# Kernel tuning notes

Measured on AMD Instinct MI355X. Metric: run time of the kernel, lower is better.

Reference implementation:

```python
"""Two-layer hybrid decoder trunk (interleaved + parallel head groups).

Layer 0 (even): RMSNorm -> one combined input projection partitioned into
  gated linear attention (GLA, chunked) heads and forgetting-attention (FoX) heads
  -> concat -> one output projection -> residual; RMSNorm -> SwiGLU -> residual.
Layer 1 (odd): RMSNorm -> one combined input projection partitioned into
  Griffin RG-LRU channel blocks (short conv + real-gated recurrence, GeLU gate branch)
  and stick-breaking attention heads -> concat -> one output projection -> residual;
  RMSNorm -> SwiGLU -> residual.
Final RMSNorm.
Input x: (BATCH, SEQ, D_MODEL) float32. Output: (BATCH, SEQ, D_MODEL).
No positional encoding anywhere: order enters only through causal decays / recurrence.
"""
import jax, jax.numpy as jnp
from jax import lax
import numpy as np

D_MODEL = 4096
BATCH = 4
SEQ = 2048
DEPTH = 2

MIX_WIDTH = D_MODEL
EPS = 1e-6
Q_BLOCK = 128
GLA_HEADS = 4
GLA_DK = D_MODEL // 16
GLA_DV = D_MODEL // 8
GLA_QK = GLA_HEADS * GLA_DK
GLA_V = GLA_HEADS * GLA_DV
GLA_GATE_RANK = 16
GLA_GATE_TAU = 16.0
GLA_CHUNK = 64
FOX_HEAD_DIM = 128
FOX_W = MIX_WIDTH // 2
FOX_HEADS = FOX_W // FOX_HEAD_DIM
RG_WIDTH = MIX_WIDTH // 2
RG_BLOCK = 256
RG_BLOCKS = RG_WIDTH // RG_BLOCK
RG_CONV = 4
RG_C = 8.0
SB_HEAD_DIM = 128
SB_W = MIX_WIDTH // 2
SB_HEADS = SB_W // SB_HEAD_DIM
D_FF = -(-8 * D_MODEL // (3 * 256)) * 256
N_EVEN = (DEPTH + 1) // 2
N_ODD = DEPTH // 2
AB_SIZES = (GLA_QK, GLA_QK, GLA_V, GLA_V, GLA_GATE_RANK, FOX_W, FOX_W, FOX_W, FOX_HEADS)
CD_SIZES = (RG_WIDTH, RG_WIDTH, SB_W, SB_W, SB_W)
AB_IN = sum(AB_SIZES)
CD_IN = sum(CD_SIZES)
AB_OUT = GLA_V + FOX_W
CD_OUT = RG_WIDTH + SB_W


def rmsnorm(x, g):
    xf = x.astype(jnp.float32)
    y = xf * lax.rsqrt(jnp.mean(xf * xf, axis=-1, keepdims=True) + EPS)
    return (y * g.astype(jnp.float32)).astype(x.dtype)


def split_cols(t, sizes):
    idx = [int(v) for v in np.cumsum(sizes)[:-1]]
    return jnp.split(t, idx, axis=-1)


def gla_chunked(q, k, v, log_a):
    B, S, H, K = q.shape
    V = v.shape[-1]
    n = S // GLA_CHUNK

    def to_chunks(t):
        return t.reshape(B, n, GLA_CHUNK, H, t.shape[-1]).transpose(1, 0, 3, 2, 4).astype(jnp.float32)

    qc, kc, vc, ac = to_chunks(q), to_chunks(k), to_chunks(v), to_chunks(log_a)
    bc = jnp.cumsum(ac, axis=-2)
    causal = jnp.tril(jnp.ones((GLA_CHUNK, GLA_CHUNK), bool))

    def step(state, inp):
        qi, ki, vi, bi = inp
        inter = jnp.einsum('bhtk,bhkv->bhtv', qi * jnp.exp(bi), state)
        diff = bi[:, :, :, None, :] - bi[:, :, None, :, :]
        decay = jnp.exp(jnp.where(causal[:, :, None], diff, -jnp.inf))
        scores = jnp.einsum('bhtk,bhsk,bhtsk->bhts', qi, ki, decay)
        intra = jnp.einsum('bhts,bhsv->bhtv', scores, vi)
        b_last = bi[:, :, -1:, :]
        k_dec = ki * jnp.exp(b_last - bi)
        state = jnp.exp(b_last[:, :, 0, :])[..., None] * state + jnp.einsum('bhsk,bhsv->bhkv', k_dec, vi)
        return state, inter + intra

    state0 = jnp.zeros((B, H, K, V), jnp.float32)
    _, out = lax.scan(step, state0, (qc, kc, vc, bc))
    return out.transpose(1, 0, 3, 2, 4).reshape(B, S, H, V)


def forgetting_attention(q, k, v, log_f):
    B, S, H, Dh = q.shape
    n = S // Q_BLOCK
    c = jnp.cumsum(log_f.astype(jnp.float32), axis=1).transpose(0, 2, 1)
    qb = q.reshape(B, n, Q_BLOCK, H, Dh).transpose(1, 0, 2, 3, 4)
    cb = c.reshape(B, H, n, Q_BLOCK).transpose(2, 0, 1, 3)
    pos_k = jnp.arange(S)
    scale = Dh ** -0.5

    def block(args):
        qi, ci, i = args
        pos_q = i * Q_BLOCK + jnp.arange(Q_BLOCK)
        logits = (jnp.einsum('bqhd,bkhd->bhqk', qi, k).astype(jnp.float32) * scale
                  + ci[:, :, :, None] - c[:, :, None, :])
        logits = jnp.where(pos_k[None, :] <= pos_q[:, None], logits, -jnp.inf)
        p = jax.nn.softmax(logits, axis=-1)
        return jnp.einsum('bhqk,bkhd->bqhd', p.astype(v.dtype), v)

    out = lax.map(block, (qb, cb, jnp.arange(n)))
    return out.transpose(1, 0, 2, 3, 4).reshape(B, S, H, Dh)


def stick_breaking_attention(q, k, v):
    B, S, H, Dh = q.shape
    n = S // Q_BLOCK
    qb = q.reshape(B, n, Q_BLOCK, H, Dh).transpose(1, 0, 2, 3, 4)
    pos_k = jnp.arange(S)
    scale = Dh ** -0.5

    def block(args):
        qi, i = args
        pos_q = i * Q_BLOCK + jnp.arange(Q_BLOCK)
        mask = (pos_k[None, :] < pos_q[:, None])[None, None]
        z = jnp.einsum('bqhd,bkhd->bhqk', qi, k).astype(jnp.float32) * scale
        log_beta = jax.nn.log_sigmoid(z)
        log_1m = jnp.where(mask, jax.nn.log_sigmoid(-z), 0.0)
        suffix = lax.cumsum(log_1m, axis=3, reverse=True) - log_1m
        a = jnp.where(mask, jnp.exp(log_beta + suffix), 0.0)
        return jnp.einsum('bhqk,bkhd->bqhd', a.astype(v.dtype), v)

    out = lax.map(block, (qb, jnp.arange(n)))
    return out.transpose(1, 0, 2, 3, 4).reshape(B, S, H, Dh)


def rg_lru_branch(xb, conv_w, conv_b, w_x, b_x, w_a, b_a, lam):
    B, S, W = xb.shape
    xc = lax.conv_general_dilated(xb, conv_w[:, None, :].astype(xb.dtype), window_strides=(1,),
                                  padding=[(RG_CONV - 1, 0)], dimension_numbers=('NWC', 'WIO', 'NWC'),
                                  feature_group_count=W) + conv_b
    xg = xc.reshape(B, S, RG_BLOCKS, RG_BLOCK)
    gate_x = jax.nn.sigmoid(jnp.einsum('bsgi,gij->bsgj', xg, w_x).reshape(B, S, W) + b_x)
    gate_a = jax.nn.sigmoid(jnp.einsum('bsgi,gij->bsgj', xg, w_a).reshape(B, S, W) + b_a)
    log_a = -RG_C * gate_a.astype(jnp.float32) * jax.nn.softplus(-lam.astype(jnp.float32))
    a = jnp.exp(log_a)
    u = jnp.sqrt(-jnp.expm1(2.0 * log_a)) * (gate_x * xc).astype(jnp.float32)

    def combine(left, right):
        a_l, b_l = left
        a_r, b_r = right
        return a_l * a_r, a_r * b_l + b_r

    _, h = lax.associative_scan(combine, (a, u), axis=1)
    return h.astype(xb.dtype)


def even_mixer(u, w_in, gla_w_gate_up, gla_b_gate, gla_norm, fox_b_f, w_out):
    B, S, _ = u.shape
    proj = u @ w_in
    gq, gk, gv, gg, glr, fq, fk, fv, ff = split_cols(proj, AB_SIZES)
    gq = gq.reshape(B, S, GLA_HEADS, GLA_DK) * (GLA_DK ** -0.5)
    gk = gk.reshape(B, S, GLA_HEADS, GLA_DK)
    gv = gv.reshape(B, S, GLA_HEADS, GLA_DV)
    log_alpha = jax.nn.log_sigmoid((glr @ gla_w_gate_up + gla_b_gate).astype(jnp.float32)) / GLA_GATE_TAU
    log_alpha = log_alpha.reshape(B, S, GLA_HEADS, GLA_DK)
    o_gla = gla_chunked(gq, gk, gv, log_alpha).astype(u.dtype)
    o_gla = rmsnorm(o_gla, gla_norm) * jax.nn.silu(gg.reshape(B, S, GLA_HEADS, GLA_DV))
    o_gla = o_gla.reshape(B, S, GLA_V)
    fq = fq.reshape(B, S, FOX_HEADS, FOX_HEAD_DIM)
    fk = fk.reshape(B, S, FOX_HEADS, FOX_HEAD_DIM)
    fv = fv.reshape(B, S, FOX_HEADS, FOX_HEAD_DIM)
    log_f = jax.nn.log_sigmoid((ff + fox_b_f).astype(jnp.float32))
    o_fox = forgetting_attention(fq, fk, fv, log_f).reshape(B, S, FOX_W)
    return jnp.concatenate([o_gla, o_fox], axis=-1) @ w_out


def odd_mixer(u, w_in, conv_w, conv_b, w_x, b_x, w_a, b_a, lam, w_out):
    B, S, _ = u.shape
    proj = u @ w_in
    ry, rx, sq, sk, sv = split_cols(proj, CD_SIZES)
    o_rg = rg_lru_branch(rx, conv_w, conv_b, w_x, b_x, w_a, b_a, lam) * jax.nn.gelu(ry)
    sq = sq.reshape(B, S, SB_HEADS, SB_HEAD_DIM)
    sk = sk.reshape(B, S, SB_HEADS, SB_HEAD_DIM)
    sv = sv.reshape(B, S, SB_HEADS, SB_HEAD_DIM)
    o_sb = stick_breaking_attention(sq, sk, sv).reshape(B, S, SB_W)
    return jnp.concatenate([o_rg, o_sb], axis=-1) @ w_out


def swiglu(u, w_gate, w_up, w_down):
    return (jax.nn.silu(u @ w_gate) * (u @ w_up)) @ w_down


def setup_inputs(seed: int = 0) -> dict:
    key = jax.random.key(seed)
    ks = jax.random.split(key, 24)
    f32 = jnp.float32

    def nrm(k, shape, fan_in):
        return jax.random.normal(k, shape, f32) * (fan_in ** -0.5)

    def gain(k, shape):
        return 1.0 + 0.02 * jax.random.normal(k, shape, f32)

    def small(k, shape):
        return 0.01 * jax.random.normal(k, shape, f32)

    u = jax.random.uniform(ks[21], (N_ODD, RG_WIDTH), f32, minval=0.9, maxval=0.999)
    p = u ** (1.0 / RG_C)
    rg_lambda = jnp.log(p) - jnp.log1p(-p)
    return {
        'x': jax.random.normal(ks[0], (BATCH, SEQ, D_MODEL), f32),
        'norm_mix': gain(ks[1], (DEPTH, D_MODEL)),
        'norm_ffn': gain(ks[2], (DEPTH, D_MODEL)),
        'ffn_w_gate': nrm(ks[3], (DEPTH, D_MODEL, D_FF), D_MODEL),
        'ffn_w_up': nrm(ks[4], (DEPTH, D_MODEL, D_FF), D_MODEL),
        'ffn_w_down': nrm(ks[5], (DEPTH, D_FF, D_MODEL), D_FF),
        'ab_w_in': nrm(ks[6], (N_EVEN, D_MODEL, AB_IN), D_MODEL),
        'gla_w_gate_up': nrm(ks[7], (N_EVEN, GLA_GATE_RANK, GLA_QK), GLA_GATE_RANK),
        'gla_b_gate': small(ks[8], (N_EVEN, GLA_QK)),
        'gla_norm': gain(ks[9], (N_EVEN, GLA_DV)),
        'fox_b_f': 3.0 + 0.5 * jax.random.normal(ks[10], (N_EVEN, FOX_HEADS), f32),
        'ab_w_out': nrm(ks[11], (N_EVEN, AB_OUT, D_MODEL), AB_OUT),
        'cd_w_in': nrm(ks[12], (N_ODD, D_MODEL, CD_IN), D_MODEL),
        'rg_conv_w': nrm(ks[13], (N_ODD, RG_CONV, RG_WIDTH), RG_CONV),
        'rg_conv_b': small(ks[14], (N_ODD, RG_WIDTH)),
        'rg_w_x': nrm(ks[15], (N_ODD, RG_BLOCKS, RG_BLOCK, RG_BLOCK), RG_BLOCK),
        'rg_b_x': small(ks[16], (N_ODD, RG_WIDTH)),
        'rg_w_a': nrm(ks[17], (N_ODD, RG_BLOCKS, RG_BLOCK, RG_BLOCK), RG_BLOCK),
        'rg_b_a': small(ks[18], (N_ODD, RG_WIDTH)),
        'rg_lambda': rg_lambda,
        'cd_w_out': nrm(ks[19], (N_ODD, CD_OUT, D_MODEL), CD_OUT),
        'final_norm': gain(ks[20], (D_MODEL,)),
    }


def reference(x, norm_mix, norm_ffn, ffn_w_gate, ffn_w_up, ffn_w_down, ab_w_in, gla_w_gate_up,
              gla_b_gate, gla_norm, fox_b_f, ab_w_out, cd_w_in, rg_conv_w, rg_conv_b, rg_w_x,
              rg_b_x, rg_w_a, rg_b_a, rg_lambda, cd_w_out, final_norm):
    h = x
    for layer in range(DEPTH):
        i = layer // 2
        u = rmsnorm(h, norm_mix[layer])
        if layer % 2 == 0:
            h = h + even_mixer(u, ab_w_in[i], gla_w_gate_up[i], gla_b_gate[i], gla_norm[i],
                               fox_b_f[i], ab_w_out[i])
        else:
            h = h + odd_mixer(u, cd_w_in[i], rg_conv_w[i], rg_conv_b[i], rg_w_x[i], rg_b_x[i],
                              rg_w_a[i], rg_b_a[i], rg_lambda[i], cd_w_out[i])
        u = rmsnorm(h, norm_ffn[layer])
        h = h + swiglu(u, ffn_w_gate[layer], ffn_w_up[layer], ffn_w_down[layer])
    return rmsnorm(h, final_norm)
```

## Files before the change

kernel.hip:

```cpp
#include <hip/hip_runtime.h>
#include <cstdio>
#include <cstdint>

#define LAS __attribute__((address_space(3)))
#define GAS __attribute__((address_space(1)))
typedef unsigned short bf16_t;
typedef short bf16x8 __attribute__((ext_vector_type(8)));
typedef short s16x4 __attribute__((ext_vector_type(4)));
typedef float f32x4 __attribute__((ext_vector_type(4)));
typedef float f32x2 __attribute__((ext_vector_type(2)));
typedef float f32x16 __attribute__((ext_vector_type(16)));
typedef unsigned u32x4 __attribute__((ext_vector_type(4)));
typedef unsigned u32x2 __attribute__((ext_vector_type(2)));

constexpr int DM = 4096, NB = 4, SEQ = 2048, MTOK = NB * SEQ;
constexpr int DFF = 11008;
constexpr int AB_MAIN = 12288;
constexpr int AB_IN = 12320, CD_IN = 10240;
constexpr int PJ_GQ = 0, PJ_GK = 1024, PJ_GV = 2048, PJ_GG = 4096, PJ_FQ = 6144, PJ_FK = 8192, PJ_FV = 10240;
constexpr int PJ_RY = 0, PJ_RX = 2048, PJ_SQ = 4096, PJ_SK = 6144, PJ_SV = 8192;
constexpr float EPS = 1e-6f;

__device__ __forceinline__ unsigned cvt_pk_bf16(float lo, float hi) { unsigned r; asm volatile("v_cvt_pk_bf16_f32 %0, %1, %2" : "=v"(r) : "v"(lo), "v"(hi)); return r; }
__device__ __forceinline__ float bf2f(bf16_t v) { return __uint_as_float(((unsigned)v) << 16); }
__device__ __forceinline__ float bflo(unsigned w) { return __uint_as_float(w << 16); }
__device__ __forceinline__ float bfhi(unsigned w) { return __uint_as_float(w & 0xffff0000u); }
__device__ __forceinline__ bf16_t f2bf(float f) { return (bf16_t)(cvt_pk_bf16(f, 0.f) & 0xffffu); }
__device__ __forceinline__ int crow(int r, int hi) { return (r & 3) + 8 * (r >> 2) + 4 * hi; }
__device__ __forceinline__ bf16x8 pack8(float a0, float a1, float a2, float a3, float a4, float a5, float a6, float a7) {
    u32x4 w = {cvt_pk_bf16(a0, a1), cvt_pk_bf16(a2, a3), cvt_pk_bf16(a4, a5), cvt_pk_bf16(a6, a7)}; return __builtin_bit_cast(bf16x8, w); }
__device__ __forceinline__ float wave_sum(float v) {
#pragma unroll
    for (int o = 1; o < 64; o <<= 1) v += __shfl_xor(v, o);
    return v; }
__device__ __forceinline__ float log_sigmoid_acc(float x) { return fminf(x, 0.f) - log1pf(expf(-fabsf(x))); }
#define LDS_WAIT() asm volatile("s_waitcnt lgkmcnt(0)" ::: "memory")
#define VM_WAIT() asm volatile("s_waitcnt vmcnt(0)" ::: "memory")
#define MFMA32(a, b, c) __builtin_amdgcn_mfma_f32_32x32x16_bf16((a), (b), (c), 0, 0, 0)
typedef LAS const char* lds_cptr;
__device__ __forceinline__ s16x4 vtr(lds_cptr p) { return __builtin_bit_cast(s16x4, __builtin_amdgcn_ds_read_tr16_b64_v4i16((LAS s16x4*)p)); }
__device__ __forceinline__ bf16x8 cat4(s16x4 lo, s16x4 hi) { bf16x8 r; r[0] = lo[0]; r[1] = lo[1]; r[2] = lo[2]; r[3] = lo[3]; r[4] = hi[0]; r[5] = hi[1]; r[6] = hi[2]; r[7] = hi[3]; return r; }

namespace pg8 {
#define PG8_LAS __attribute__((address_space(3)))
typedef unsigned short bf16_t;
typedef short bf16x8 __attribute__((ext_vector_type(8)));
typedef float f32x4 __attribute__((ext_vector_type(4)));
typedef unsigned u32x4 __attribute__((ext_vector_type(4)));
constexpr int BM = 256, BK = 64, HALF = 128, HTB = HALF * BK * 2  , STAGE_BYTES = 8 * HTB, NXCD = 8, WGM = 8;

__host__ __device__ __forceinline__ int lds_byte(int r, int c) { const int st = (r >> 4) * 2 + (c >> 5), rr = r & 15, cc = c & 31, ob = rr * 64 + cc * 2; return st * 1024 + (ob ^ (((ob >> 9) & 1) << 5)); }
__host__ __device__ __forceinline__ void stage_rc(int b, int& R, int& C) { const int st = b / 1024, sb = b % 1024, swz = sb ^ (((sb >> 9) & 1) << 5); R = (st >> 1) * 16 + swz / 64; C = (st & 1) * 32 + (swz % 64) / 2; }
__host__ __device__ __forceinline__ int perm32(int rho) { const int n = rho >> 4, i = rho & 15; return 8 * (i >> 2) + 4 * n + (i & 3); }

struct Unit { int pm, pn; };
struct Gemm { const bf16_t* A; const bf16_t* Bt; int M, N, K; };

struct StaticOrder {
    int nM, nN, nwg, G, c;
    __host__ __device__ void init(int M, int N, int G_, int c_) { nM = M / BM; nN = N / BM; nwg = nM * nN; G = G_; c = c_; }
    __host__ __device__ bool next(int i, Unit& u) const {
        const long L = (long)i * G + c; if (L >= nwg) return false;
        int wgid = (int)L; { const int q = nwg / NXCD, r = nwg % NXCD, xcd = wgid % NXCD, off = wgid / NXCD; wgid = (xcd < r ? xcd * (q + 1) : r * (q + 1) + (xcd - r) * q) + off; }
        const int nig = WGM * nN, gid = wgid / nig, fm = gid * WGM, gsz = (nM - fm) < WGM ? (nM - fm) : WGM;
        u.pm = fm + ((wgid % nig) % gsz); u.pn = (wgid % nig) / gsz; return true;
    }
    __device__ __forceinline__ void a_ready(const Unit&) const {}
    __device__ __forceinline__ void done(const Unit&) const {}
};
__device__ __forceinline__ unsigned cvt_pk_bf16(float lo, float hi) { unsigned r; asm volatile("v_cvt_pk_bf16_f32 %0, %1, %2" : "=v"(r) : "v"(lo), "v"(hi)); return r; }

struct EpiBf16 {
    static constexpr bool PERM = true, AFTER_DRAIN = false;
    bf16_t* O; int ldc;
    __device__ __forceinline__ void operator()(const f32x4 (&acc)[2][2][4][2], const Unit& u, int wr, int wc, int fr, int fq) const {
        const int row0 = u.pm * BM + wr * 64 + fr, col0 = u.pn * BM + wc * 32 + 8 * fq;
#pragma unroll
        for (int ai = 0; ai < 2; ++ai)
#pragma unroll
            for (int m = 0; m < 4; ++m) { bf16_t* rowp = O + (size_t)(row0 + ai * HALF + m * 16) * ldc + col0;
#pragma unroll
                for (int bj = 0; bj < 2; ++bj) { const f32x4 v0 = acc[ai][bj][m][0], v1 = acc[ai][bj][m][1];
                    u32x4 w; w.x = cvt_pk_bf16(v0[0], v0[1]); w.y = cvt_pk_bf16(v0[2], v0[3]); w.z = cvt_pk_bf16(v1[0], v1[1]); w.w = cvt_pk_bf16(v1[2], v1[3]);
                    *(u32x4*)(rowp + bj * HALF) = w; } }
    }
};
struct EpiRes {
    static constexpr bool PERM = false, AFTER_DRAIN = false;
    const float* base; float* out; int ldc;
    __device__ __forceinline__ void operator()(const f32x4 (&acc)[2][2][4][2], const Unit& u, int wr, int wc, int fr, int fq) const {
        const int row0 = u.pm * BM + wr * 64 + fr, col0 = u.pn * BM + wc * 32 + 4 * fq;
#pragma unroll
        for (int ai = 0; ai < 2; ++ai)
#pragma unroll
            for (int m = 0; m < 4; ++m) { const size_t off = (size_t)(row0 + ai * HALF + m * 16) * ldc + col0;
#pragma unroll
                for (int bj = 0; bj < 2; ++bj)
#pragma unroll
                    for (int n = 0; n < 2; ++n) { const f32x4 bs = *(const f32x4*)(base + off + bj * HALF + n * 16); *(f32x4*)(out + off + bj * HALF + n * 16) = bs + acc[ai][bj][m][n]; }
                asm volatile("" ::: "memory"); }
    }
};
struct EpiSwiGLU {
    static constexpr bool PERM = true, AFTER_DRAIN = false;
    bf16_t* O; int ldc;
    __device__ __forceinline__ void operator()(const f32x4 (&acc)[2][2][4][2], const Unit& u, int wr, int wc, int fr, int fq) const {
        const int row0 = u.pm * BM + wr * 64 + fr, col0 = u.pn * HALF + wc * 32 + 8 * fq;
#pragma unroll
        for (int ai = 0; ai < 2; ++ai)
#pragma unroll
            for (int m = 0; m < 4; ++m) { bf16_t* rowp = O + (size_t)(row0 + ai * HALF + m * 16) * ldc + col0; float a[8];
#pragma unroll
                for (int n = 0; n < 2; ++n)
#pragma unroll
                    for (int i = 0; i < 4; ++i) { const float g = acc[ai][0][m][n][i], up = acc[ai][1][m][n][i]; a[4 * n + i] = g * up * __builtin_amdgcn_rcpf(1.0f + __expf(-g)); }
                u32x4 w; w.x = cvt_pk_bf16(a[0], a[1]); w.y = cvt_pk_bf16(a[2], a[3]); w.z = cvt_pk_bf16(a[4], a[5]); w.w = cvt_pk_bf16(a[6], a[7]);
                *(u32x4*)rowp = w; }
    }
};

template <class Epi, class Sched, bool ALIGN_EPI = false, bool SP2 = false>
__device__ __forceinline__ void gemm_phase(PG8_LAS unsigned char* lds, const Gemm g, const Sched& S, const Epi& E) {
    const int tid = threadIdx.x, wid = __builtin_amdgcn_readfirstlane(tid >> 6), lane = tid & 63, wr = wid >> 2, wc = wid & 3, fr = lane & 15, fq = lane >> 4;
    const int K = g.K, nt = K / BK;
    unsigned voffA[2], voffB[2];
#pragma unroll
    for (int i = 0; i < 2; ++i) { int R, C; stage_rc(tid * 16 + i * 8192, R, C); const int Rb = Epi::PERM ? ((R & ~31) + perm32(R & 31)) : R;
        voffA[i] = (unsigned)(R * K + C) * 2u; voffB[i] = (unsigned)(Rb * K + C) * 2u; }
    const size_t kstep = (size_t)(BK * 2);
    const size_t hstep = (size_t)HALF * K * 2;
    const size_t tstep = 2 * hstep;
    const unsigned ldsw = (unsigned)wid * 1024u;
    const int aoff = lds_byte(wr * 64 + fr, fq * 8), boff = lds_byte(wc * 32 + fr, fq * 8);
#define PG8_SA(b, h) (((b) * 2 + (h)) * HTB)
#define PG8_SB(b, h) ((4 + (b) * 2 + (h)) * HTB)
#define PG8_STAGE(bufoff, gbase, voff) do { _Pragma("unroll") for (int _i = 0; _i < 2; ++_i) \
        __builtin_amdgcn_global_load_lds((const unsigned*)((const char*)(gbase) + (voff)[_i]), (PG8_LAS unsigned*)(lds + (bufoff) + ldsw + _i * 8192), 16, 0, 0); } while (0)
#define PG8_LDA(dst, b, h) do { _Pragma("unroll") for (int m = 0; m < 4; ++m) _Pragma("unroll") for (int k = 0; k < 2; ++k) dst[m][k] = *(const PG8_LAS bf16x8*)(lds + PG8_SA(b, h) + aoff + m * 2048 + k * 1024); } while (0)
#define PG8_LDB(dst, b, h) do { _Pragma("unroll") for (int n = 0; n < 2; ++n) _Pragma("unroll") for (int k = 0; k < 2; ++k) dst[n][k] = *(const PG8_LAS bf16x8*)(lds + PG8_SB(b, h) + boff + n * 2048 + k * 1024); } while (0)
#define PG8_MMA(ai, bj, At, Bt) do { __builtin_amdgcn_s_setprio(1); _Pragma("unroll") for (int m = 0; m < 4; ++m) _Pragma("unroll") for (int n = 0; n < 2; ++n) _Pragma("unroll") for (int k = 0; k < 2; ++k) \
        acc[ai][bj][m][n] = __builtin_amdgcn_mfma_f32_16x16x32_bf16(Bt[n][k], At[m][k], acc[ai][bj][m][n], 0, 0, 0); __builtin_amdgcn_s_setprio(0); } while (0)
#define PG8_WAIT_V(n) asm volatile("s_waitcnt vmcnt(" #n ")" ::: "memory")
#define PG8_WAIT_L(n) asm volatile("s_waitcnt lgkmcnt(" #n ")" ::: "memory")
#define PG8_BAR __builtin_amdgcn_s_barrier()
#define PG8_SCHED __builtin_amdgcn_sched_barrier(0)
    Unit cur, nxt; int ui = 0;
    if (!S.next(0, cur)) return;
    f32x4 acc[2][2][4][2];
#pragma unroll
    for (int a = 0; a < 2; ++a)
#pragma unroll
        for (int b = 0; b < 2; ++b)
#pragma unroll
            for (int m = 0; m < 4; ++m)
#pragma unroll
                for (int n = 0; n < 2; ++n) acc[a][b][m][n] = (f32x4){0.f, 0.f, 0.f, 0.f};
    bf16x8 At[4][2], B0[2][2], B1[2][2];
    const char* cA = (const char*)g.A + (size_t)cur.pm * tstep; const char* cB = (const char*)g.Bt + (size_t)cur.pn * tstep;
    S.a_ready(cur);
    if constexpr (SP2) {
        PG8_STAGE(PG8_SB(0, 0), cB, voffB); PG8_STAGE(PG8_SB(0, 1), cB + hstep, voffB); PG8_STAGE(PG8_SA(0, 0), cA, voffA); PG8_STAGE(PG8_SA(0, 1), cA + hstep, voffA);
        if (wr == 1) PG8_BAR;
        PG8_WAIT_V(2); PG8_BAR;
        PG8_STAGE(PG8_SB(1, 0), cB + kstep, voffB); PG8_STAGE(PG8_SA(1, 0), cA + kstep, voffA); PG8_STAGE(PG8_SB(1, 1), cB + hstep + kstep, voffB);
        PG8_WAIT_V(6); PG8_BAR;
    } else {
        PG8_STAGE(PG8_SB(0, 0), cB, voffB); PG8_STAGE(PG8_SA(0, 0), cA, voffA); PG8_STAGE(PG8_SB(0, 1), cB + hstep, voffB); PG8_STAGE(PG8_SA(0, 1), cA + hstep, voffA);
        if (wr == 1) PG8_BAR;
        PG8_WAIT_V(4); PG8_BAR;
        PG8_STAGE(PG8_SB(1, 0), cB + kstep, voffB); PG8_STAGE(PG8_SA(1, 0), cA + kstep, voffA); PG8_STAGE(PG8_SB(1, 1), cB + hstep + kstep, voffB);
        PG8_WAIT_V(6); PG8_BAR;
    }
    for (;;) {
        const bool has_next = S.next(ui + 1, nxt);
        const char* nA = has_next ? (const char*)g.A + (size_t)nxt.pm * tstep : cA; const char* nB = has_next ? (const char*)g.Bt + (size_t)nxt.pn * tstep : cB;
        for (int t = 0; t < nt; t += 2) {
            const bool last = (t == nt - 2);
            const char* a1 = cA + (size_t)(t + 1) * kstep;
            const char* a2 = last ? nA : cA + (size_t)(t + 2) * kstep; const char* b2 = last ? nB : cB + (size_t)(t + 2) * kstep;
            const char* a3 = a2 + kstep; const char* b3 = b2 + kstep;
            if (last && has_next) S.a_ready(nxt);
            if constexpr (SP2) {
            PG8_LDB(B0, 0, 0); PG8_LDB(B1, 0, 1); PG8_SCHED; PG8_LDA(At, 0, 0); PG8_STAGE(PG8_SA(1, 1), a1 + hstep, voffA);
            PG8_WAIT_V(8); PG8_WAIT_L(0); PG8_BAR; PG8_MMA(0, 0, At, B0); PG8_MMA(0, 1, At, B1); PG8_BAR; PG8_SCHED;
            PG8_LDA(At, 0, 1); PG8_STAGE(PG8_SB(0, 0), b2, voffB); PG8_STAGE(PG8_SB(0, 1), b2 + hstep, voffB); PG8_STAGE(PG8_SA(0, 0), a2, voffA);
            PG8_WAIT_V(8); PG8_WAIT_L(0); PG8_BAR; PG8_MMA(1, 0, At, B0); PG8_MMA(1, 1, At, B1); PG8_BAR; PG8_SCHED;
            PG8_LDB(B0, 1, 0); PG8_LDB(B1, 1, 1); PG8_SCHED; PG8_LDA(At, 1, 0); PG8_STAGE(PG8_SA(0, 1), a2 + hstep, voffA);
            PG8_WAIT_V(8); PG8_WAIT_L(0); PG8_BAR; PG8_MMA(0, 0, At, B0); PG8_MMA(0, 1, At, B1); PG8_BAR; PG8_SCHED;
            PG8_LDA(At, 1, 1); PG8_STAGE(PG8_SB(1, 0), b3, voffB); PG8_STAGE(PG8_SB(1, 1), b3 + hstep, voffB); PG8_STAGE(PG8_SA(1, 0), a3, voffA);
            PG8_WAIT_V(8); PG8_WAIT_L(0); PG8_BAR; PG8_MMA(1, 0, At, B0); PG8_MMA(1, 1, At, B1); PG8_BAR; PG8_SCHED;
            } else {
            PG8_LDB(B0, 0, 0); PG8_SCHED; PG8_LDA(At, 0, 0); PG8_STAGE(PG8_SA(1, 1), a1 + hstep, voffA);
            PG8_WAIT_L(8); PG8_BAR; PG8_WAIT_L(0); PG8_MMA(0, 0, At, B0); PG8_BAR; PG8_SCHED;
            PG8_LDB(B1, 0, 1); PG8_STAGE(PG8_SB(0, 0), b2, voffB);
            PG8_BAR; PG8_WAIT_L(0); PG8_MMA(0, 1, At, B1); PG8_BAR;
            PG8_LDA(At, 0, 1); PG8_STAGE(PG8_SA(0, 0), a2, voffA);
            PG8_BAR; PG8_WAIT_L(0); PG8_MMA(1, 0, At, B0); PG8_BAR; PG8_SCHED;
            PG8_STAGE(PG8_SB(0, 1), b2 + hstep, voffB);
            PG8_WAIT_V(6); PG8_BAR; PG8_MMA(1, 1, At, B1); PG8_BAR;
            PG8_LDB(B0, 1, 0); PG8_SCHED; PG8_LDA(At, 1, 0); PG8_STAGE(PG8_SA(0, 1), a2 + hstep, voffA);
            PG8_WAIT_L(8); PG8_BAR; PG8_WAIT_L(0); PG8_MMA(0, 0, At, B0); PG8_BAR; PG8_SCHED;
            PG8_LDB(B1, 1, 1); PG8_STAGE(PG8_SB(1, 0), b3, voffB);
            PG8_BAR; PG8_WAIT_L(0); PG8_MMA(0, 1, At, B1); PG8_BAR;
            PG8_LDA(At, 1, 1); PG8_STAGE(PG8_SA(1, 0), a3, voffA);
            PG8_BAR; PG8_WAIT_L(0); PG8_MMA(1, 0, At, B0); PG8_BAR; PG8_SCHED;
            PG8_STAGE(PG8_SB(1, 1), b3 + hstep, voffB);
            PG8_WAIT_V(6); PG8_BAR; PG8_MMA(1, 1, At, B1); PG8_BAR;
            }
        }
        if constexpr (ALIGN_EPI) { if (wr == 0) PG8_BAR; }
        if constexpr (!Epi::AFTER_DRAIN) { E(acc, cur, wr, wc, fr, fq); S.done(cur); }
        if (!has_next) break;
#pragma unroll
        for (int a = 0; a < 2; ++a)
#pragma unroll
            for (int b = 0; b < 2; ++b)
#pragma unroll
                for (int m = 0; m < 4; ++m)
#pragma unroll
                    for (int n = 0; n < 2; ++n) acc[a][b][m][n] = (f32x4){0.f, 0.f, 0.f, 0.f};
        cur = nxt; cA = nA; cB = nB; ++ui;
        if constexpr (ALIGN_EPI) { if (wr == 1) PG8_BAR; }
    }
    PG8_WAIT_V(0);
    if constexpr (!ALIGN_EPI) { if (wr == 0) PG8_BAR; }
    PG8_BAR;
    if constexpr (Epi::AFTER_DRAIN) { E.fused(acc, cur, wr, wc, fr, fq, lds, wid, lane); S.done(cur); }
#undef PG8_SA
#undef PG8_SB
#undef PG8_STAGE
#undef PG8_LDA
#undef PG8_LDB
#undef PG8_MMA
#undef PG8_WAIT_V
#undef PG8_WAIT_L
#undef PG8_BAR
#undef PG8_SCHED
}
}
#define XB_TMO      128
#define XB_XCNT(j)  (256  + 64 * (j))
#define XB_XSUB(j)  (1280 + 64 * (j))
#define XB_XGEN(j)  (2304 + 64 * (j))
#define XB_TOP      3328
#define XB_TOPGEN   3392
#define XCD_BAR_WORDS 3456
#define XB_SPIN_CAP (1u << 18)

__device__ __forceinline__ unsigned xb_ld(unsigned* p)              { return __hip_atomic_load(p, __ATOMIC_RELAXED, __HIP_MEMORY_SCOPE_AGENT); }
__device__ __forceinline__ unsigned xb_add(unsigned* p, unsigned v) { return __hip_atomic_fetch_add(p, v, __ATOMIC_RELAXED, __HIP_MEMORY_SCOPE_AGENT); }
__device__ __forceinline__ unsigned xb_xcc_id() { return (unsigned)__builtin_amdgcn_s_getreg((3 << 11) | 20) & 0xFu; }
#define XB_SPIN(cond, bar) do { unsigned _sp = 0; while (cond) { __builtin_amdgcn_s_sleep(1); \
    if ((++_sp & 255u) == 0u) { if (xb_ld(&(bar)[XB_TMO])) break; if (_sp > XB_SPIN_CAP) { atomicAdd(&(bar)[XB_TMO], 1u); break; } } } } while (0)

struct XcdBarrier {
    unsigned* bar; unsigned x;
    volatile LAS unsigned* st;
};

__device__ __forceinline__ XcdBarrier xcd_barrier_post(unsigned* bar, volatile LAS unsigned* st) {
    XcdBarrier b; b.bar = bar; b.x = xb_xcc_id(); b.st = st;
    if (threadIdx.x == 0) (void)xb_add(&bar[XB_XCNT(b.x)], 1u);
    return b;
}
__device__ __forceinline__ void xcd_barrier_complete(unsigned* bar, unsigned x, unsigned& nloc, unsigned& nx) {
    const unsigned G = gridDim.x * gridDim.y * gridDim.z;
    unsigned sum, cnt, mine, sp = 0u;
    for (;;) {
        sum = 0u; cnt = 0u; mine = 0u;
#pragma unroll
        for (unsigned j = 0; j < 16; ++j) { const unsigned c = xb_ld(&bar[XB_XCNT(j)]); sum += c; cnt += (c > 0u) ? 1u : 0u; mine = (j == x) ? c : mine; }
        if (sum == G) break;
        __builtin_amdgcn_s_sleep(1);
        if ((++sp & 255u) == 0u) { if (xb_ld(&bar[XB_TMO])) break; if (sp > XB_SPIN_CAP) { atomicAdd(&bar[XB_TMO], 1u); break; } }
    }
    nloc = mine > 0u ? mine : 1u; nx = cnt > 0u ? cnt : 1u;
}

__device__ __forceinline__ void xcd_barrier(const XcdBarrier& b) {
    asm volatile("s_waitcnt vmcnt(0)" ::: "memory");
    __syncthreads();
    if (threadIdx.x == 0) {
        unsigned* bar = b.bar;
        __builtin_amdgcn_s_waitcnt(0);
        unsigned nloc = b.st[0], nx = b.st[1];
        if (nloc == 0u) { xcd_barrier_complete(bar, b.x, nloc, nx); b.st[0] = nloc; b.st[1] = nx; }
        const unsigned old = xb_add(&bar[XB_XSUB(b.x)], 1u);
        const unsigned gen = old / nloc;
        if (old + 1u == (gen + 1u) * nloc) {
            __builtin_amdgcn_fence(__ATOMIC_RELEASE, "agent");
            asm volatile("s_waitcnt vmcnt(0)" ::: "memory");
            const unsigned og = xb_add(&bar[XB_TOP], 1u);
            const unsigned tg = og / nx;
            if (og + 1u == (tg + 1u) * nx) xb_add(&bar[XB_TOPGEN], 1u);
            else XB_SPIN(xb_ld(&bar[XB_TOPGEN]) == tg, bar);
            __builtin_amdgcn_fence(__ATOMIC_ACQUIRE, "agent");
            xb_add(&bar[XB_XGEN(b.x)], 1u);
            asm volatile("s_waitcnt vmcnt(0)" ::: "memory");
        } else {
            XB_SPIN(xb_ld(&bar[XB_XGEN(b.x)]) == gen, bar);
            __builtin_amdgcn_fence(__ATOMIC_ACQUIRE, "agent");
            asm volatile("s_waitcnt vmcnt(0)" ::: "memory");
        }
    }
    __syncthreads();
}
constexpr size_t MiB = 1u << 20;
constexpr size_t WS_CTL = 0, CTL_ZERO_BYTES = 1 * MiB;
constexpr size_t WS_WAB_IN = 1 * MiB, WS_WAB_OUT = 97 * MiB, WS_WGU0 = 129 * MiB, WS_WDN0 = 301 * MiB, WS_WCD_IN = 387 * MiB, WS_WCD_OUT = 467 * MiB, WS_WGU1 = 499 * MiB, WS_WDN1 = 671 * MiB;
constexpr size_t WS_WSMALL = 757 * MiB, WS_WRG = 758 * MiB;
constexpr size_t WS_U = 760 * MiB, WS_PROJ = 824 * MiB, WS_O = 1016 * MiB, WS_H = 1080 * MiB;
constexpr size_t WS_ACT = WS_PROJ;
constexpr size_t WS_SMALL32 = 1208 * MiB, WS_CF = 1209 * MiB, WS_QT = 1210 * MiB, WS_KDT = 1226 * MiB, WS_PM = 1242 * MiB, WS_GDEC = 1246 * MiB, WS_ORAW = 1247 * MiB, WS_SSQ = 1311 * MiB;
constexpr size_t WS_END = 1313 * MiB;
constexpr int CW_BAR = 4096;

constexpr int RING_BYTES = 131072;
constexpr int LDSCTL_OFF = RING_BYTES, MISC_OFF = LDSCTL_OFF + 320;
constexpr int LDS_BYTES = 147456;
constexpr int NWAVES = 8, NTHR = 512;

struct Params {
    const float *x, *norm_mix, *norm_ffn, *ffn_w_gate, *ffn_w_up, *ffn_w_down, *ab_w_in, *gla_w_gate_up, *gla_b_gate, *gla_norm, *fox_b_f, *ab_w_out,
                *cd_w_in, *rg_conv_w, *rg_conv_b, *rg_w_x, *rg_b_x, *rg_w_a, *rg_b_a, *rg_lambda, *cd_w_out, *final_norm;
    float* out; unsigned char* ws; int ph_lo, ph_hi;
};

__device__ __forceinline__ void tr_item(const float* W, int ldn, int K, int n_src0, bf16_t* WT, int row_dst0, LAS float* scr, int kb, int lane) {
    const int k0 = 64 * kb;
#pragma unroll 8
    for (int i = 0; i < 32; ++i) { const int kk = 2 * i + (lane >> 5); scr[kk * 33 + (lane & 31)] = W[(size_t)(k0 + kk) * ldn + n_src0 + (lane & 31)]; }
    LDS_WAIT(); asm volatile("" ::: "memory");
    const int c = lane & 7;
#pragma unroll
    for (int j = 0; j < 4; ++j) { const int n = (lane >> 3) + 8 * j; const LAS float* s = scr + (8 * c) * 33 + n;
        u32x4 o; o.x = cvt_pk_bf16(s[0 * 33], s[1 * 33]); o.y = cvt_pk_bf16(s[2 * 33], s[3 * 33]); o.z = cvt_pk_bf16(s[4 * 33], s[5 * 33]); o.w = cvt_pk_bf16(s[6 * 33], s[7 * 33]);
        *(u32x4*)(WT + (size_t)(row_dst0 + n) * K + k0 + 8 * c) = o; }
    LDS_WAIT(); asm volatile("" ::: "memory");
}
#define TR_JOB(W_, ldn_, K_, nsrc0_, ncols_, WT_, rdst0_) { constexpr int nnb_ = (ncols_) / 32, nit_ = ((K_) / 64) * nnb_; \
    if (r < nit_) { const int kb_ = r / nnb_, nb_ = r % nnb_; tr_item((W_), (ldn_), (K_), (nsrc0_) + 32 * nb_, (WT_), (rdst0_) + 32 * nb_, scr, kb_, lane); continue; } r -= nit_; }
#define TR_JOB_GU(W_, WT_, off_) { constexpr int nnb_ = DFF / 32, nit_ = (DM / 64) * nnb_; \
    if (r < nit_) { const int kb_ = r / nnb_, nb_ = r % nnb_, c0_ = 32 * nb_; tr_item((W_), DFF, DM, c0_, (WT_), 256 * (c0_ / 128) + (c0_ % 128) + (off_), scr, kb_, lane); continue; } r -= nit_; }

__device__ __forceinline__ void rms_row_bf16(const float* xrow, const float* g, bf16_t* orow, int lane) {
    const f32x4* xr = (const f32x4*)xrow + lane; const f32x4* gr = (const f32x4*)g + lane;
    f32x4 v[16]; float s = 0.f;
#pragma unroll
    for (int j = 0; j < 16; ++j) { v[j] = xr[64 * j]; s += (v[j].x * v[j].x + v[j].y * v[j].y) + (v[j].z * v[j].z + v[j].w * v[j].w); }
    const float rstd = 1.0f / sqrtf(wave_sum(s) * (1.0f / DM) + EPS);
    u32x2* o8 = (u32x2*)orow + lane;
#pragma unroll
    for (int j = 0; j < 16; ++j) { const f32x4 gg = gr[64 * j]; u32x2 w; w.x = cvt_pk_bf16(v[j].x * rstd * gg.x, v[j].y * rstd * gg.y); w.y = cvt_pk_bf16(v[j].z * rstd * gg.z, v[j].w * rstd * gg.w); o8[64 * j] = w; }
}
__device__ __forceinline__ void rms_row_f32(const float* xrow, const float* g, float* orow, int lane) {
    const f32x4* xr = (const f32x4*)xrow + lane; const f32x4* gr = (const f32x4*)g + lane;
    f32x4 v[16]; float s = 0.f;
#pragma unroll
    for (int j = 0; j < 16; ++j) { v[j] = xr[64 * j]; s += (v[j].x * v[j].x + v[j].y * v[j].y) + (v[j].z * v[j].z + v[j].w * v[j].w); }
    const float rstd = 1.0f / sqrtf(wave_sum(s) * (1.0f / DM) + EPS);
    f32x4* o = (f32x4*)orow + lane;
#pragma unroll
    for (int j = 0; j < 16; ++j) { const f32x4 gg = gr[64 * j]; o[64 * j] = v[j] * rstd * gg; }
}
__device__ __forceinline__ void phase_rms_bf16(const float* src, const float* g, bf16_t* dst, int gw, int ngw, int lane) {
    for (int m = gw; m < MTOK; m += ngw) rms_row_bf16(src + (size_t)m * DM, g, dst + (size_t)m * DM, lane);
}

__device__ __forceinline__ void phase_p0(const Params& p, LAS unsigned char* lds, int gw, int ngw, int wave, int lane) {
    unsigned char* ws = p.ws;
    LAS float* scr = (LAS float*)(lds + wave * 8704);
    bf16_t* WAB_IN = (bf16_t*)(ws + WS_WAB_IN); bf16_t* WAB_OUT = (bf16_t*)(ws + WS_WAB_OUT); bf16_t* WGU0 = (bf16_t*)(ws + WS_WGU0); bf16_t* WDN0 = (bf16_t*)(ws + WS_WDN0);
    bf16_t* WCD_IN = (bf16_t*)(ws + WS_WCD_IN); bf16_t* WCD_OUT = (bf16_t*)(ws + WS_WCD_OUT); bf16_t* WGU1 = (bf16_t*)(ws + WS_WGU1); bf16_t* WDN1 = (bf16_t*)(ws + WS_WDN1);
    bf16_t* WRG = (bf16_t*)(ws + WS_WRG);
    constexpr int I_AB = (DM / 64) * (6144 / 32), I_SQ = (DM / 64) * (DM / 32), I_CD = (DM / 64) * (CD_IN / 32), I_GU = (DM / 64) * (DFF / 32), I_DN = (DFF / 64) * (DM / 32), I_RG = 16 * (256 / 64) * (256 / 32);
    constexpr int NITEMS = 2 * I_AB + 2 * I_SQ + I_CD + 4 * I_GU + 2 * I_DN + I_RG;
    for (int it = gw; it < NITEMS; it += ngw) {
        int r = it;
        TR_JOB(p.ab_w_in, AB_IN, DM, 0, 6144, WAB_IN, 0)
        TR_JOB(p.ab_w_in, AB_IN, DM, 6160, 6144, WAB_IN, 6144)
        TR_JOB(p.ab_w_out, DM, DM, 0, DM, WAB_OUT, 0)
        TR_JOB_GU(p.ffn_w_gate, WGU0, 0)
        TR_JOB_GU(p.ffn_w_up, WGU0, 128)
        TR_JOB(p.ffn_w_down, DM, DFF, 0, DM, WDN0, 0)
        TR_JOB(p.cd_w_in, CD_IN, DM, 0, CD_IN, WCD_IN, 0)
        TR_JOB(p.cd_w_out, DM, DM, 0, DM, WCD_OUT, 0)
        TR_JOB_GU(p.ffn_w_gate + (size_t)DM * DFF, WGU1, 0)
        TR_JOB_GU(p.ffn_w_up + (size_t)DM * DFF, WGU1, 128)
        TR_JOB(p.ffn_w_down + (size_t)DFF * DM, DM, DFF, 0, DM, WDN1, 0)
        {
            const int mat = r / 32, rr = r % 32, kb_ = rr / 8, nb_ = rr % 8;
            const float* W = (mat < 8 ? p.rg_w_x : p.rg_w_a) + (size_t)(mat & 7) * 65536;
            tr_item(W, 256, 256, 32 * nb_, WRG + (size_t)mat * 65536, 32 * nb_, scr, kb_, lane);
        }
    }
    { bf16_t* WS_ = (bf16_t*)(ws + WS_WSMALL);
      for (int i = gw * 64 + lane; i < 32 * DM; i += ngw * 64) { const int c = i & 31, k = i >> 5; const int sc = c < 16 ? 6144 + c : 12304 + (c - 16);
          WS_[(size_t)c * DM + k] = f2bf(p.ab_w_in[(size_t)k * AB_IN + sc]); } }
    phase_rms_bf16(p.x, p.norm_mix, (bf16_t*)(ws + WS_U), gw, ngw, lane);
}

__device__ __forceinline__ void phase_small32(const Params& p, LAS unsigned char* lds, int wave, int lane) {
    const bf16_t* U = (const bf16_t*)(p.ws + WS_U); const bf16_t* WS_ = (const bf16_t*)(p.ws + WS_WSMALL); float* S32 = (float*)(p.ws + WS_SMALL32);
    LAS float* red = (LAS float*)lds;
    const int h = lane >> 5, c = lane & 31;
    for (int unit = blockIdx.x; unit < MTOK / 32; unit += gridDim.x) {
        const int row0 = unit * 32, kbase = wave * 512;
        f32x16 acc; for (int i = 0; i < 16; ++i) acc[i] = 0.f;
        const bf16_t* ap = U + (size_t)(row0 + c) * DM + kbase + 8 * h; const bf16_t* bp = WS_ + (size_t)c * DM + kbase + 8 * h;
#pragma unroll 8
        for (int s = 0; s < 32; ++s) { const bf16x8 a = *(const bf16x8*)(ap + 16 * s), b = *(const bf16x8*)(bp + 16 * s); acc = MFMA32(a, b, acc); }
#pragma unroll
        for (int r = 0; r < 16; ++r) red[(wave * 32 + crow(r, h)) * 33 + c] = acc[r];
        __syncthreads();
        for (int i = threadIdx.x; i < 1024; i += NTHR) { const int t = i >> 5, cc = i & 31; float s = 0.f;
#pragma unroll
            for (int w = 0; w < 8; ++w) s += red[(w * 32 + t) * 33 + cc];
            S32[(size_t)(row0 + t) * 32 + cc] = s; }
        __syncthreads();
    }
}

__device__ __forceinline__ void phase_fox_cumsum(const Params& p, int gw, int ngw, int lane) {
    const float* S32 = (const float*)(p.ws + WS_SMALL32); float* CF = (float*)(p.ws + WS_CF);
    for (int u = gw; u < NB * 16; u += ngw) { const int b = u >> 4, hd = u & 15; const float bias = p.fox_b_f[hd];
        float v[32]; float run = 0.f;
#pragma unroll
        for (int i = 0; i < 32; ++i) { const int t = 32 * lane + i; run += log_sigmoid_acc(S32[(size_t)(b * SEQ + t) * 32 + 16 + hd] + bias); v[i] = run; }
        float incl = run;
#pragma unroll
        for (int o = 1; o < 64; o <<= 1) { const float t = __shfl_up(incl, o); if (lane >= o) incl += t; }
        const float off = incl - run;
#pragma unroll
        for (int i = 0; i < 32; ++i) CF[(size_t)u * SEQ + 32 * lane + i] = v[i] + off;
    }
}

constexpr int GP_PITCH = 528;
__device__ __forceinline__ void phase_gla_pre(const Params& p, LAS unsigned char* lds, int wave, int lane) {
    const unsigned char* ws = p.ws;
    const bf16_t* PROJ = (const bf16_t*)(ws + WS_PROJ); const float* S32 = (const float*)(ws + WS_SMALL32);
    bf16_t* QT = (bf16_t*)(ws + WS_QT); bf16_t* KDT = (bf16_t*)(ws + WS_KDT); bf16_t* PM = (bf16_t*)(ws + WS_PM); float* GDEC = (float*)(ws + WS_GDEC);
    LAS float* G = (LAS float*)lds;
    LAS float* TOT = (LAS float*)(lds + 4096);
    LAS unsigned char* QTl = lds + 8192;
    LAS unsigned char* KTl = lds + 8192 + 64 * GP_PITCH;
    const int tid = threadIdx.x, k = tid & 255, th = tid >> 8, h = lane >> 5;
    for (int unit = blockIdx.x; unit < NB * 4 * 32; unit += gridDim.x) {
        const int b = unit >> 7, hd = (unit >> 5) & 3, c = unit & 31, R0 = b * SEQ + 64 * c;
        for (int i = tid; i < 1024; i += NTHR) G[i] = S32[(size_t)(R0 + (i >> 4)) * 32 + (i & 15)];
        float w[16];
#pragma unroll
        for (int r = 0; r < 16; ++r) w[r] = p.gla_w_gate_up[r * 1024 + hd * 256 + k];
        const float bias = p.gla_b_gate[hd * 256 + k];
        __syncthreads();
        float bc[32]; float run = 0.f;
#pragma unroll
        for (int tt = 0; tt < 32; ++tt) { const LAS f32x4* g4 = (const LAS f32x4*)(G + (32 * th + tt) * 16); float xx = bias;
#pragma unroll
            for (int q4 = 0; q4 < 4; ++q4) { const f32x4 gv = g4[q4]; xx += gv.x * w[4 * q4] + gv.y * w[4 * q4 + 1] + gv.z * w[4 * q4 + 2] + gv.w * w[4 * q4 + 3]; }
            run += log_sigmoid_acc(xx) * (1.0f / 16.0f); bc[tt] = run; }
        TOT[th * 256 + k] = run;
        __syncthreads();
        const float t0 = TOT[k], t1 = TOT[256 + k], blast = t0 + t1, boff = th ? t0 : 0.f;
        if (th == 0) GDEC[(size_t)unit * 256 + k] = expf(blast);
        const bf16_t* qp = PROJ + (size_t)(R0 + 32 * th) * AB_MAIN + PJ_GQ + hd * 256 + k; const bf16_t* kp = PROJ + (size_t)(R0 + 32 * th) * AB_MAIN + PJ_GK + hd * 256 + k;
        bf16_t* qto = QT + (size_t)(R0 + 32 * th) * 1024 + hd * 256 + k;
        bf16_t* kdo = KDT + ((size_t)unit * 256 + k) * 64 + 32 * th;
#pragma unroll
        for (int t8 = 0; t8 < 4; ++t8) { float kd[8];
#pragma unroll
            for (int i = 0; i < 8; ++i) { const int tt = 8 * t8 + i; const float bb = bc[tt] + boff;
                const float qv = bf2f(qp[(size_t)tt * AB_MAIN]), kv = bf2f(kp[(size_t)tt * AB_MAIN]);
                const float qt = qv * 0.0625f * expf(bb), kt = kv * expf(-bb); kd[i] = kv * expf(blast - bb);
                const bf16_t qb = f2bf(qt);
                *(LAS bf16_t*)(QTl + (32 * th + tt) * GP_PITCH + 2 * k) = qb; *(LAS bf16_t*)(KTl + (32 * th + tt) * GP_PITCH + 2 * k) = f2bf(kt);
                qto[(size_t)tt * 1024] = qb; }
            u32x4 o; o.x = cvt_pk_bf16(kd[0], kd[1]); o.y = cvt_pk_bf16(kd[2], kd[3]); o.z = cvt_pk_bf16(kd[4], kd[5]); o.w = cvt_pk_bf16(kd[6], kd[7]);
            *(u32x4*)(kdo + 8 * t8) = o; }
        __syncthreads();
        if (wave < 4) { const int ti = wave & 1, si = wave >> 1;
            f32x16 acc; for (int i = 0; i < 16; ++i) acc[i] = 0.f;
            const LAS unsigned char* ap = QTl + (32 * ti + (lane & 31)) * GP_PITCH + 16 * h; const LAS unsigned char* bp = KTl + (32 * si + (lane & 31)) * GP_PITCH + 16 * h;
#pragma unroll
            for (int s = 0; s < 16; ++s) { const bf16x8 a = *(const LAS bf16x8*)(ap + 32 * s), bb = *(const LAS bf16x8*)(bp + 32 * s); acc = MFMA32(a, bb, acc); }
            const int sc = 32 * si + (lane & 31);
#pragma unroll
            for (int r = 0; r < 16; ++r) { const int t = 32 * ti + crow(r, h); PM[(size_t)unit * 4096 + t * 64 + sc] = f2bf(sc <= t ? acc[r] : 0.f); }
        }
        __syncthreads();
    }
}

constexpr int VT_PITCH = 144;
__device__ __forceinline__ void phase_gla_seq(const Params& p, LAS unsigned char* lds, int wave, int lane) {
    const unsigned char* ws = p.ws;
    const bf16_t* PROJ = (const bf16_t*)(ws + WS_PROJ); const bf16_t* QT = (const bf16_t*)(ws + WS_QT); const bf16_t* KDT = (const bf16_t*)(ws + WS_KDT); const bf16_t* PM = (const bf16_t*)(ws + WS_PM);
    const float* GDEC = (const float*)(ws + WS_GDEC); float* ORAW = (float*)(p.ws + WS_ORAW); float* SSQ = (float*)(p.ws + WS_SSQ);
    LAS float* RED = (LAS float*)lds;
    LAS unsigned char* VT = lds + 65536;
    const int tid = threadIdx.x, h = lane >> 5, l31 = lane & 31;
    for (int unit = blockIdx.x; unit < NB * 4 * 16; unit += gridDim.x) {
        const int b = unit >> 6, hd = (unit >> 4) & 3, vs = unit & 15, v0 = 32 * vs;
        f32x16 S; for (int i = 0; i < 16; ++i) S[i] = 0.f;
        for (int c = 0; c < 32; ++c) {
            const int R0 = b * SEQ + 64 * c, cu = (b * 4 + hd) * 32 + c;
            LAS unsigned char* vt = VT + (c & 1) * (32 * VT_PITCH);
            { const int s = tid >> 3, v4 = (tid & 7) * 4; const u32x2 raw = *(const u32x2*)(PROJ + (size_t)(R0 + s) * AB_MAIN + PJ_GV + hd * 512 + v0 + v4);
              *(LAS bf16_t*)(vt + (v4 + 0) * VT_PITCH + 2 * s) = (bf16_t)(raw.x & 0xffffu); *(LAS bf16_t*)(vt + (v4 + 1) * VT_PITCH + 2 * s) = (bf16_t)(raw.x >> 16);
              *(LAS bf16_t*)(vt + (v4 + 2) * VT_PITCH + 2 * s) = (bf16_t)(raw.y & 0xffffu); *(LAS bf16_t*)(vt + (v4 + 3) * VT_PITCH + 2 * s) = (bf16_t)(raw.y >> 16); }
            bf16x8 qa[2][2];
#pragma unroll
            for (int ti = 0; ti < 2; ++ti)
#pragma unroll
                for (int s2 = 0; s2 < 2; ++s2) { const bf16_t* q = QT + (size_t)(R0 + 32 * ti + l31) * 1024 + hd * 256 + 32 * wave + 16 * s2 + 4 * h;
                    const s16x4 lo = *(const s16x4*)q, hi = *(const s16x4*)(q + 8); qa[ti][s2] = cat4(lo, hi); }
            bf16x8 kda[4];
#pragma unroll
            for (int ss = 0; ss < 4; ++ss) kda[ss] = *(const bf16x8*)(KDT + ((size_t)cu * 256 + 32 * wave + l31) * 64 + 16 * ss + 8 * h);
            const int tip = wave & 1, ssp = wave >> 1;
            const bf16x8 pa = *(const bf16x8*)(PM + (size_t)cu * 4096 + (32 * tip + l31) * 64 + 16 * ssp + 8 * h);
            f32x4 gd[4];
#pragma unroll
            for (int g = 0; g < 4; ++g) gd[g] = *(const f32x4*)(GDEC + (size_t)cu * 256 + 32 * wave + 8 * g + 4 * h);
            __syncthreads();
            f32x16 oacc[2];
#pragma unroll
            for (int ti = 0; ti < 2; ++ti) for (int i = 0; i < 16; ++i) oacc[ti][i] = 0.f;
            const bf16x8 sb0 = pack8(S[0], S[1], S[2], S[3], S[4], S[5], S[6], S[7]), sb1 = pack8(S[8], S[9], S[10], S[11], S[12], S[13], S[14], S[15]);
#pragma unroll
            for (int ti = 0; ti < 2; ++ti) { oacc[ti] = MFMA32(qa[ti][0], sb0, oacc[ti]); oacc[ti] = MFMA32(qa[ti][1], sb1, oacc[ti]); }
            bf16x8 vb[4];
#pragma unroll
            for (int ss = 0; ss < 4; ++ss) vb[ss] = *(const LAS bf16x8*)(vt + l31 * VT_PITCH + 32 * ss + 16 * h);
            { const bf16x8 vbp = ssp == 0 ? vb[0] : ssp == 1 ? vb[1] : ssp == 2 ? vb[2] : vb[3];
              if (tip == 0) oacc[0] = MFMA32(pa, vbp, oacc[0]); else oacc[1] = MFMA32(pa, vbp, oacc[1]); }
#pragma unroll
            for (int r = 0; r < 16; ++r) S[r] *= gd[r >> 2][r & 3];
#pragma unroll
            for (int ss = 0; ss < 4; ++ss) S = MFMA32(kda[ss], vb[ss], S);
#pragma unroll
            for (int ti = 0; ti < 2; ++ti)
#pragma unroll
                for (int r = 0; r < 16; ++r) RED[(wave * 64 + 32 * ti + crow(r, h)) * 32 + l31] = oacc[ti][r];
            __syncthreads();
            { const int t = tid >> 3, v4 = (tid & 7) * 4; f32x4 o = {0.f, 0.f, 0.f, 0.f};
#pragma unroll
              for (int w = 0; w < 8; ++w) o += *(const LAS f32x4*)(RED + (w * 64 + t) * 32 + v4);
              *(f32x4*)(ORAW + (size_t)(R0 + t) * 2048 + hd * 512 + v0 + v4) = o;
              float q = (o.x * o.x + o.y * o.y) + (o.z * o.z + o.w * o.w);
              q += __shfl_xor(q, 1); q += __shfl_xor(q, 2); q += __shfl_xor(q, 4);
              if ((tid & 7) == 0) SSQ[(size_t)(R0 + t) * 64 + hd * 16 + vs] = q; }
        }
        __syncthreads();
    }
}

__device__ __forceinline__ void phase_gla_post(const Params& p, int gw, int ngw, int lane) {
    const bf16_t* PROJ = (const bf16_t*)(p.ws + WS_PROJ); const float* ORAW = (const float*)(p.ws + WS_ORAW); const float* SSQ = (const float*)(p.ws + WS_SSQ); bf16_t* O = (bf16_t*)(p.ws + WS_O);
    const f32x4 gn0 = *(const f32x4*)(p.gla_norm + 8 * lane), gn1 = *(const f32x4*)(p.gla_norm + 8 * lane + 4);
    for (int u = gw; u < MTOK * 4; u += ngw) { const int row = u >> 2, hd = u & 3;
        float ss = 0.f;
#pragma unroll
        for (int i = 0; i < 4; ++i) { const f32x4 s4 = *(const f32x4*)(SSQ + (size_t)row * 64 + hd * 16 + 4 * i); ss += (s4.x + s4.y) + (s4.z + s4.w); }
        const float rstd = 1.0f / sqrtf(ss * (1.0f / 512.0f) + EPS);
        const f32x4 o0 = *(const f32x4*)(ORAW + (size_t)row * 2048 + hd * 512 + 8 * lane), o1 = *(const f32x4*)(ORAW + (size_t)row * 2048 + hd * 512 + 8 * lane + 4);
        const u32x4 gr = *(const u32x4*)(PROJ + (size_t)row * AB_MAIN + PJ_GG + hd * 512 + 8 * lane);
        float g[8] = {bflo(gr.x), bfhi(gr.x), bflo(gr.y), bfhi(gr.y), bflo(gr.z), bfhi(gr.z), bflo(gr.w), bfhi(gr.w)};
        float o[8] = {o0.x * gn0.x, o0.y * gn0.y, o0.z * gn0.z, o0.w * gn0.w, o1.x * gn1.x, o1.y * gn1.y, o1.z * gn1.z, o1.w * gn1.w};
#pragma unroll
        for (int i = 0; i < 8; ++i) o[i] = o[i] * rstd * g[i] / (1.0f + __expf(-g[i]));
        u32x4 w; w.x = cvt_pk_bf16(o[0], o[1]); w.y = cvt_pk_bf16(o[2], o[3]); w.z = cvt_pk_bf16(o[4], o[5]); w.w = cvt_pk_bf16(o[6], o[7]);
        *(u32x4*)(O + (size_t)row * DM + hd * 512 + 8 * lane) = w; }
}

constexpr int AK_PITCH = 272, AV_PITCH = 320;
constexpr int AK_BYTES = 64 * AK_PITCH, AV_BYTES = 64 * AV_PITCH;
constexpr int A_KOFF = 0, A_VOFF = 2 * AK_BYTES, A_COFF = A_VOFF + 2 * AV_BYTES;
constexpr float ATT_SCALE = 0.08838834764831845f;
constexpr float LOG2E = 1.4426950408889634f;

struct AttnIO { const bf16_t* Q; const bf16_t* K; const bf16_t* V; int ld; bf16_t* O; int ldo; };

__device__ __forceinline__ void attn_stage_load(const AttnIO& io, size_t rowbase, int hd, int key0, u32x4 (&kr)[2], u32x4 (&vr)[2], int tid) {
#pragma unroll
    for (int i = 0; i < 2; ++i) { const int idx = tid + NTHR * i, r = idx >> 4, ch = idx & 15; const size_t off = (rowbase + key0 + r) * (size_t)io.ld + hd * 128 + ch * 8;
        kr[i] = *(const u32x4*)(io.K + off); vr[i] = *(const u32x4*)(io.V + off); }
}
__device__ __forceinline__ void attn_stage_store(LAS unsigned char* lds, int buf, const u32x4 (&kr)[2], const u32x4 (&vr)[2], int tid) {
#pragma unroll
    for (int i = 0; i < 2; ++i) { const int idx = tid + NTHR * i, r = idx >> 4, ch = idx & 15;
        *(LAS u32x4*)(lds + A_KOFF + buf * AK_BYTES + r * AK_PITCH + ch * 16) = kr[i]; *(LAS u32x4*)(lds + A_VOFF + buf * AV_BYTES + r * AV_PITCH + ch * 16) = vr[i]; }
}
__device__ __forceinline__ void attn_qk(LAS unsigned char* lds, int buf, const bf16x8 (&qf)[8], f32x16& s0, f32x16& s1, int lane) {
    const LAS unsigned char* kp = lds + A_KOFF + buf * AK_BYTES + (lane & 31) * AK_PITCH + (lane >> 5) * 16;
    for (int i = 0; i < 16; ++i) { s0[i] = 0.f; s1[i] = 0.f; }
#pragma unroll
    for (int s = 0; s < 8; ++s) { const bf16x8 a0 = *(const LAS bf16x8*)(kp + 32 * s), a1 = *(const LAS bf16x8*)(kp + 32 * AK_PITCH + 32 * s);
        s0 = MFMA32(a0, qf[s], s0); s1 = MFMA32(a1, qf[s], s1); }
}
__device__ __forceinline__ void attn_pv(LAS unsigned char* lds, int buf, const f32x16& p0, const f32x16& p1, f32x16 (&o)[4], int lane) {
    const lds_cptr vp = (lds_cptr)(lds + A_VOFF + buf * AV_BYTES + (4 * (lane >> 5) + ((lane & 15) >> 2)) * AV_PITCH + (((lane >> 4) & 1) * 16 + (lane & 3) * 4) * 2);
    const bf16x8 pf00 = pack8(p0[0], p0[1], p0[2], p0[3], p0[4], p0[5], p0[6], p0[7]), pf01 = pack8(p0[8], p0[9], p0[10], p0[11], p0[12], p0[13], p0[14], p0[15]);
    const bf16x8 pf10 = pack8(p1[0], p1[1], p1[2], p1[3], p1[4], p1[5], p1[6], p1[7]), pf11 = pack8(p1[8], p1[9], p1[10], p1[11], p1[12], p1[13], p1[14], p1[15]);
#pragma unroll
    for (int dt = 0; dt < 4; ++dt) {
        const bf16x8 a00 = cat4(vtr(vp + (0) * AV_PITCH + dt * 64), vtr(vp + (8) * AV_PITCH + dt * 64));
        const bf16x8 a01 = cat4(vtr(vp + (16) * AV_PITCH + dt * 64), vtr(vp + (24) * AV_PITCH + dt * 64));
        const bf16x8 a10 = cat4(vtr(vp + (32) * AV_PITCH + dt * 64), vtr(vp + (40) * AV_PITCH + dt * 64));
        const bf16x8 a11 = cat4(vtr(vp + (48) * AV_PITCH + dt * 64), vtr(vp + (56) * AV_PITCH + dt * 64));
        o[dt] = MFMA32(a00, pf00, o[dt]); o[dt] = MFMA32(a01, pf01, o[dt]); o[dt] = MFMA32(a10, pf10, o[dt]); o[dt] = MFMA32(a11, pf11, o[dt]);
    }
}
__device__ __forceinline__ void attn_store_o(const AttnIO& io, size_t row, int hd, const f32x16 (&o)[4], float scl, int lane) {
    bf16_t* op = io.O + row * (size_t)io.ldo + hd * 128 + 4 * (lane >> 5);
#pragma unroll
    for (int dt = 0; dt < 4; ++dt)
#pragma unroll
        for (int g = 0; g < 4; ++g) { u32x2 w; w.x = cvt_pk_bf16(o[dt][4 * g] * scl, o[dt][4 * g + 1] * scl); w.y = cvt_pk_bf16(o[dt][4 * g + 2] * scl, o[dt][4 * g + 3] * scl);
            *(u32x2*)(op + 32 * dt + 8 * g) = w; }
}

__device__ __forceinline__ void fox_unit(const AttnIO& io, const float* CF, LAS unsigned char* lds, int b, int hd, int qb, int wave, int lane) {
    const int tid = threadIdx.x, h = lane >> 5, l31 = lane & 31;
    const size_t rowbase = (size_t)b * SEQ; const int qpos = 256 * qb + 32 * wave + l31;
    const float* cf = CF + (size_t)(b * 16 + hd) * SEQ;
    bf16x8 qf[8];
#pragma unroll
    for (int s = 0; s < 8; ++s) qf[s] = *(const bf16x8*)(io.Q + (rowbase + qpos) * (size_t)io.ld + hd * 128 + 16 * s + 8 * h);
    const float cq = cf[qpos] * LOG2E;
    f32x16 o[4];
#pragma unroll
    for (int dt = 0; dt < 4; ++dt) for (int i = 0; i < 16; ++i) o[dt][i] = 0.f;
    float m = -1e30f, l = 0.f;
    const int ntiles = 4 * qb + 4;
    u32x4 kr[2], vr[2];
    LAS float* cks = (LAS float*)(lds + A_COFF);
    attn_stage_load(io, rowbase, hd, 0, kr, vr, tid);
    attn_stage_store(lds, 0, kr, vr, tid);
    if (tid < 64) cks[tid] = cf[tid] * LOG2E;
    __syncthreads();
    for (int j = 0; j < ntiles; ++j) {
        const int buf = j & 1; const bool more = j + 1 < ntiles;
        float cnext = 0.f;
        if (more) { attn_stage_load(io, rowbase, hd, 64 * (j + 1), kr, vr, tid); if (tid < 64) cnext = cf[64 * (j + 1) + tid] * LOG2E; }
        if (64 * j <= 256 * qb + 32 * wave + 31) {
            f32x16 s0, s1; attn_qk(lds, buf, qf, s0, s1, lane);
            const LAS float* ck = cks + buf * 64;
            float mx = -__builtin_inff();
#pragma unroll
            for (int g = 0; g < 4; ++g) { const f32x4 c0 = *(const LAS f32x4*)(ck + 8 * g + 4 * h), c1 = *(const LAS f32x4*)(ck + 32 + 8 * g + 4 * h);
#pragma unroll
                for (int i = 0; i < 4; ++i) { const int r = 4 * g + i, key = 64 * j + 8 * g + 4 * h + i;
                    float y0 = s0[r] * (ATT_SCALE * LOG2E) + (cq - c0[i]), y1 = s1[r] * (ATT_SCALE * LOG2E) + (cq - c1[i]);
                    y0 = key <= qpos ? y0 : -__builtin_inff(); y1 = key + 32 <= qpos ? y1 : -__builtin_inff();
                    s0[r] = y0; s1[r] = y1; mx = fmaxf(mx, fmaxf(y0, y1)); } }
            mx = fmaxf(mx, __shfl_xor(mx, 32));
            const float mn = fmaxf(m, mx), alpha = __builtin_amdgcn_exp2f(m - mn); m = mn;
            float ps = 0.f;
#pragma unroll
            for (int r = 0; r < 16; ++r) { s0[r] = __builtin_amdgcn_exp2f(s0[r] - mn); s1[r] = __builtin_amdgcn_exp2f(s1[r] - mn); ps += s0[r] + s1[r]; }
            l = l * alpha + ps;
#pragma unroll
            for (int dt = 0; dt < 4; ++dt) for (int i = 0; i < 16; ++i) o[dt][i] *= alpha;
            attn_pv(lds, buf, s0, s1, o, lane);
        }
        if (more) { attn_stage_store(lds, buf ^ 1, kr, vr, tid); if (tid < 64) cks[(buf ^ 1) * 64 + tid] = cnext; }
        __syncthreads();
    }
    l += __shfl_xor(l, 32);
    attn_store_o(io, rowbase + qpos, hd, o, 1.0f / l, lane);
}

__device__ __forceinline__ void sb_subtile(f32x16& s, int keybase, int qpos, int h, float& R) {
    float lb[16], l1[16];
#pragma unroll
    for (int r = 0; r < 16; ++r) { const float z = s[r] * ATT_SCALE; const int key = keybase + crow(r, h);
        const float lp = __logf(1.0f + __expf(-fabsf(z)));
        lb[r] = fminf(z, 0.f) - lp; l1[r] = key < qpos ? lb[r] - z : 0.f; }
    float T[4], Tp[4];
#pragma unroll
    for (int g = 0; g < 4; ++g) { T[g] = (l1[4 * g] + l1[4 * g + 1]) + (l1[4 * g + 2] + l1[4 * g + 3]); Tp[g] = __shfl_xor(T[g], 32); }
    float run = R;
#pragma unroll
    for (int g = 3; g >= 0; --g) {
        const float off = h ? run : run + Tp[g];
        const float sf2 = l1[4 * g + 3], sf1 = sf2 + l1[4 * g + 2], sf0 = sf1 + l1[4 * g + 1];
        const float e3 = lb[4 * g + 3] + off, e2 = lb[4 * g + 2] + off + sf2, e1 = lb[4 * g + 1] + off + sf1, e0 = lb[4 * g] + off + sf0;
        const int key = keybase + 8 * g + 4 * h;
        s[4 * g + 3] = key + 3 < qpos ? __builtin_amdgcn_exp2f(e3 * LOG2E) : 0.f; s[4 * g + 2] = key + 2 < qpos ? __builtin_amdgcn_exp2f(e2 * LOG2E) : 0.f;
        s[4 * g + 1] = key + 1 < qpos ? __builtin_amdgcn_exp2f(e1 * LOG2E) : 0.f; s[4 * g] = key < qpos ? __builtin_amdgcn_exp2f(e0 * LOG2E) : 0.f;
        run += T[g] + Tp[g];
    }
    R = run;
}
__device__ __forceinline__ void sb_unit(const AttnIO& io, LAS unsigned char* lds, int b, int hd, int qb, int wave, int lane) {
    const int tid = threadIdx.x, h = lane >> 5, l31 = lane & 31;
    const size_t rowbase = (size_t)b * SEQ; const int qpos = 256 * qb + 32 * wave + l31;
    bf16x8 qf[8];
#pragma unroll
    for (int s = 0; s < 8; ++s) qf[s] = *(const bf16x8*)(io.Q + (rowbase + qpos) * (size_t)io.ld + hd * 128 + 16 * s + 8 * h);
    f32x16 o[4];
#pragma unroll
    for (int dt = 0; dt < 4; ++dt) for (int i = 0; i < 16; ++i) o[dt][i] = 0.f;
    float R = 0.f;
    const int ntiles = 4 * qb + 4;
    u32x4 kr[2], vr[2];
    attn_stage_load(io, rowbase, hd, 64 * (ntiles - 1), kr, vr, tid);
    attn_stage_store(lds, 0, kr, vr, tid);
    __syncthreads();
    for (int jj = 0; jj < ntiles; ++jj) {
        const int j = ntiles - 1 - jj, buf = jj & 1; const bool more = jj + 1 < ntiles;
        if (more) attn_stage_load(io, rowbase, hd, 64 * (j - 1), kr, vr, tid);
        if (64 * j < 256 * qb + 32 * wave + 31) {
            f32x16 s0, s1; attn_qk(lds, buf, qf, s0, s1, lane);
            sb_subtile(s1, 64 * j + 32, qpos, h, R);
            sb_subtile(s0, 64 * j, qpos, h, R);
            attn_pv(lds, buf, s0, s1, o, lane);
        }
        if (more) attn_stage_store(lds, buf ^ 1, kr, vr, tid);
        __syncthreads();
    }
    attn_store_o(io, rowbase + qpos, hd, o, 1.0f, lane);
}

constexpr int RG_XPITCH = 528;
constexpr int RG_XC = 0, RG_GX = 128 * RG_XPITCH, RG_GA = RG_GX + 128 * 32 * 4, RG_HB = RG_GA + 128 * 32 * 4;
__device__ __forceinline__ float gelu_tanh(float x) { const float u = 0.7978845608028654f * (x + 0.044715f * x * x * x); const float e = __expf(2.0f * u); const float th = 1.0f - 2.0f / (e + 1.0f); return 0.5f * x * (1.0f + th); }
__device__ __forceinline__ void phase_rg(const Params& p, LAS unsigned char* lds, int wave, int lane) {
    const unsigned char* ws = p.ws;
    const bf16_t* PROJ = (const bf16_t*)(ws + WS_PROJ); const bf16_t* WRG = (const bf16_t*)(ws + WS_WRG); bf16_t* O = (bf16_t*)(p.ws + WS_O);
    const int tid = threadIdx.x, h = lane >> 5, l31 = lane & 31;
    LAS float* GX = (LAS float*)(lds + RG_GX); LAS float* GA = (LAS float*)(lds + RG_GA); LAS float* HB = (LAS float*)(lds + RG_HB);
    for (int unit = blockIdx.x; unit < NB * 8 * 8; unit += gridDim.x) {
        const int b = unit >> 6, g = (unit >> 3) & 7, js = unit & 7, cb = 256 * g, c0 = cb + 32 * js;
        const int gate = wave >> 2, ti = wave & 3;
        bf16x8 wf[16];
        { const bf16_t* wp = WRG + ((size_t)(gate * 8 + g) * 256 + 32 * js + l31) * 256 + 8 * h;
#pragma unroll
          for (int s = 0; s < 16; ++s) wf[s] = *(const bf16x8*)(wp + 16 * s); }
        const float gbias = (gate ? p.rg_b_a : p.rg_b_x)[c0 + l31];
        const int ci = tid & 255, th = tid >> 8;
        const float cw0 = p.rg_conv_w[0 * 2048 + cb + ci], cw1 = p.rg_conv_w[1 * 2048 + cb + ci], cw2 = p.rg_conv_w[2 * 2048 + cb + ci], cw3 = p.rg_conv_w[3 * 2048 + cb + ci], cbias = p.rg_conv_b[cb + ci];
        const float lam = p.rg_lambda[c0 + l31]; const float spl = fmaxf(-lam, 0.f) + log1pf(expf(-fabsf(lam)));
        float hstate = 0.f;
        for (int tt = 0; tt < SEQ / 128; ++tt) {
            const int T0 = 128 * tt; const size_t R0 = (size_t)b * SEQ + T0;
            { const int t0 = 64 * th; const bf16_t* rx = PROJ + (R0 + t0) * CD_IN + PJ_RX + cb + ci;
              float x0 = 0.f, x1 = 0.f, x2 = 0.f;
              if (T0 + t0 >= 3) { x0 = bf2f(rx[-3 * (ptrdiff_t)CD_IN]); x1 = bf2f(rx[-2 * (ptrdiff_t)CD_IN]); x2 = bf2f(rx[-1 * (ptrdiff_t)CD_IN]); }
#pragma unroll 8
              for (int t = 0; t < 64; ++t) { const float x3 = bf2f(rx[(size_t)t * CD_IN]); const float xc = cbias + cw0 * x0 + cw1 * x1 + cw2 * x2 + cw3 * x3;
                  *(LAS bf16_t*)(lds + RG_XC + (t0 + t) * RG_XPITCH + 2 * ci) = f2bf(xc); x0 = x1; x1 = x2; x2 = x3; } }
            __syncthreads();
            { f32x16 acc; for (int i = 0; i < 16; ++i) acc[i] = 0.f;
              const LAS unsigned char* ap = lds + RG_XC + (32 * ti + l31) * RG_XPITCH + 16 * h;
#pragma unroll
              for (int s = 0; s < 16; ++s) { const bf16x8 a = *(const LAS bf16x8*)(ap + 32 * s); acc = MFMA32(a, wf[s], acc); }
              LAS float* gout = gate ? GA : GX;
#pragma unroll
              for (int r = 0; r < 16; ++r) { const float v = acc[r] + gbias; gout[(32 * ti + crow(r, h)) * 32 + l31] = 1.0f / (1.0f + __expf(-v)); } }
            __syncthreads();
            { const int jj = tid & 31, tq = tid >> 5;
              const float lamj = p.rg_lambda[c0 + jj]; const float splj = fmaxf(-lamj, 0.f) + log1pf(expf(-fabsf(lamj)));
#pragma unroll
              for (int i = 0; i < 8; ++i) { const int t = tq * 8 + i; const float ga = GA[t * 32 + jj], gx = GX[t * 32 + jj];
                  const float la = -8.0f * ga * splj; const float a = expf(la); const float mult = sqrtf(-expm1f(2.0f * la));
                  const float xc = bf2f(*(const LAS bf16_t*)(lds + RG_XC + t * RG_XPITCH + 2 * (32 * js + jj)));
                  GA[t * 32 + jj] = a; GX[t * 32 + jj] = mult * gx * xc; } }
            __syncthreads();
            if (wave == 0 && lane < 32) {
#pragma unroll 8
                for (int t = 0; t < 128; ++t) { hstate = GA[t * 32 + lane] * hstate + GX[t * 32 + lane]; HB[t * 32 + lane] = hstate; } }
            __syncthreads();
            { const int jj = tid & 31, tq = tid >> 5;
#pragma unroll
              for (int i = 0; i < 8; ++i) { const int t = tq * 8 + i; const float ry = bf2f(PROJ[(R0 + t) * CD_IN + PJ_RY + c0 + jj]);
                  O[(R0 + t) * DM + c0 + jj] = f2bf(HB[t * 32 + jj] * gelu_tanh(ry)); } }
        }
        (void)spl; (void)lam;
        __syncthreads();
    }
}

#ifndef MK_N_LAUNCHES
#define MK_N_LAUNCHES 1
#endif
constexpr int N_PHASES = 19;
struct Args { Params p; int li, pad; };

__device__ __forceinline__ void attn_phase_fox(const Params& p, LAS unsigned char* lds, int wave, int lane) {
    const bf16_t* PROJ = (const bf16_t*)(p.ws + WS_PROJ);
    const AttnIO io{PROJ + PJ_FQ, PROJ + PJ_FK, PROJ + PJ_FV, AB_MAIN, (bf16_t*)(p.ws + WS_O) + 2048, DM};
    const float* CF = (const float*)(p.ws + WS_CF);
    for (int pr = blockIdx.x; pr < 256; pr += gridDim.x) { const int b = pr >> 6, hd = (pr >> 2) & 15, x = pr & 3;
        fox_unit(io, CF, lds, b, hd, 7 - x, wave, lane);
        fox_unit(io, CF, lds, b, hd, x, wave, lane); }
}
__device__ __forceinline__ void attn_phase_sb(const Params& p, LAS unsigned char* lds, int wave, int lane) {
    const bf16_t* PROJ = (const bf16_t*)(p.ws + WS_PROJ);
    const AttnIO io{PROJ + PJ_SQ, PROJ + PJ_SK, PROJ + PJ_SV, CD_IN, (bf16_t*)(p.ws + WS_O) + 2048, DM};
    for (int pr = blockIdx.x; pr < 256; pr += gridDim.x) { const int b = pr >> 6, hd = (pr >> 2) & 15, x = pr & 3;
        sb_unit(io, lds, b, hd, 7 - x, wave, lane);
        sb_unit(io, lds, b, hd, x, wave, lane); }
}

template <int layer>
__device__ __forceinline__ void layer_phases(const Params& p, LAS unsigned char* lds, const XcdBarrier& bar, int lo, int hi, int G, int gw, int ngw, int wave, int lane) {
    unsigned char* ws = p.ws;
    bf16_t* U = (bf16_t*)(ws + WS_U); bf16_t* PROJ = (bf16_t*)(ws + WS_PROJ); bf16_t* O = (bf16_t*)(ws + WS_O); float* H = (float*)(ws + WS_H); bf16_t* ACT = (bf16_t*)(ws + WS_ACT);
#define IN(k) (lo <= (k) && (k) < hi)
#define SEAM(k) do { if ((k) + 1 < hi) xcd_barrier(bar); } while (0)
        constexpr int kb = 1 + 9 * layer;
        if (IN(kb)) {
            if (layer == 0) {
                pg8::Gemm g{U, (const bf16_t*)(ws + WS_WAB_IN), MTOK, AB_MAIN, DM}; pg8::StaticOrder S; S.init(MTOK, AB_MAIN, G, (int)blockIdx.x);
                pg8::EpiBf16 E{PROJ, AB_MAIN};
                pg8::gemm_phase<pg8::EpiBf16, pg8::StaticOrder, true, true>(lds, g, S, E);
                __syncthreads();
                phase_small32(p, lds, wave, lane);
            } else {
                pg8::Gemm g{U, (const bf16_t*)(ws + WS_WCD_IN), MTOK, CD_IN, DM}; pg8::StaticOrder S; S.init(MTOK, CD_IN, G, (int)blockIdx.x);
                pg8::EpiBf16 E{PROJ, CD_IN};
                pg8::gemm_phase<pg8::EpiBf16, pg8::StaticOrder, true, true>(lds, g, S, E);
            }
            SEAM(kb);
        }
        if (layer == 0 && IN(kb + 1)) { phase_fox_cumsum(p, gw, ngw, lane); phase_gla_pre(p, lds, wave, lane); SEAM(kb + 1); }
        if (IN(kb + 2)) {
            if (layer == 0) { phase_gla_seq(p, lds, wave, lane); __syncthreads(); attn_phase_fox(p, lds, wave, lane); }
            else { phase_rg(p, lds, wave, lane); __syncthreads(); attn_phase_sb(p, lds, wave, lane); }
            SEAM(kb + 2);
        }
        if (layer == 0 && IN(kb + 3)) { phase_gla_post(p, gw, ngw, lane); SEAM(kb + 3); }
        if (IN(kb + 4)) {
            pg8::Gemm g{O, (const bf16_t*)(ws + (layer ? WS_WCD_OUT : WS_WAB_OUT)), MTOK, DM, DM}; pg8::StaticOrder S; S.init(MTOK, DM, G, (int)blockIdx.x);
            pg8::EpiRes E{layer ? (const float*)H : p.x, H, DM};
            pg8::gemm_phase<pg8::EpiRes, pg8::StaticOrder, true, true>(lds, g, S, E);
            SEAM(kb + 4);
        }
        if (IN(kb + 5)) { phase_rms_bf16(H, p.norm_ffn + layer * DM, U, gw, ngw, lane); SEAM(kb + 5); }
        if (IN(kb + 6)) {
            pg8::Gemm g{U, (const bf16_t*)(ws + (layer ? WS_WGU1 : WS_WGU0)), MTOK, 2 * DFF, DM}; pg8::StaticOrder S; S.init(MTOK, 2 * DFF, G, (int)blockIdx.x);
            pg8::EpiSwiGLU E{ACT, DFF};
            pg8::gemm_phase<pg8::EpiSwiGLU, pg8::StaticOrder, true, true>(lds, g, S, E);
            SEAM(kb + 6);
        }
        if (IN(kb + 7)) {
            pg8::Gemm g{ACT, (const bf16_t*)(ws + (layer ? WS_WDN1 : WS_WDN0)), MTOK, DM, DFF}; pg8::StaticOrder S; S.init(MTOK, DM, G, (int)blockIdx.x);
            pg8::EpiRes E{H, H, DM};
            pg8::gemm_phase<pg8::EpiRes, pg8::StaticOrder, true, true>(lds, g, S, E);
            SEAM(kb + 7);
        }
        if (IN(kb + 8)) {
            if (layer == 0) { phase_rms_bf16(H, p.norm_mix + DM, U, gw, ngw, lane); SEAM(kb + 8); }
            else { for (int m = gw; m < MTOK; m += ngw) rms_row_f32(H + (size_t)m * DM, p.final_norm, p.out + (size_t)m * DM, lane); }
        }
#undef IN
#undef SEAM
}

__global__ void __launch_bounds__(NTHR, 2) hybrid_fwd(Args args) {
    extern __shared__ __attribute__((aligned(16))) unsigned char lds_raw[];
    LAS unsigned char* lds = (LAS unsigned char*)lds_raw;
    const Params& p = args.p;
    const int tid = threadIdx.x, lane = tid & 63, wave = __builtin_amdgcn_readfirstlane(tid >> 6);
    const int G = gridDim.x, gw = blockIdx.x * NWAVES + wave, ngw = G * NWAVES;
    for (int u = tid; u < (LDS_BYTES - LDSCTL_OFF) / 4; u += NTHR) ((LAS unsigned*)(lds + LDSCTL_OFF))[u] = 0u;
    __syncthreads();
    unsigned* ctl = (unsigned*)(p.ws + WS_CTL);
    XcdBarrier bar = xcd_barrier_post(ctl + CW_BAR + args.li * XCD_BAR_WORDS, (volatile LAS unsigned*)(lds + MISC_OFF) + 8);
    const int lo = p.ph_lo, hi = p.ph_hi;
#define IN(k) (lo <= (k) && (k) < hi)
#define SEAM(k) do { if ((k) + 1 < hi) xcd_barrier(bar); } while (0)
    if (IN(0)) { phase_p0(p, lds, gw, ngw, wave, lane); __syncthreads(); SEAM(0); }

    layer_phases<0>(p, lds, bar, lo, hi, G, gw, ngw, wave, lane);
    layer_phases<1>(p, lds, bar, lo, hi, G, gw, ngw, wave, lane);
#undef IN
#undef SEAM
}

extern "C" void kernel_launch(void* const* d_in, const int* in_sizes, int n_in, void* d_out, int out_size, void* d_ws, size_t ws_size, hipStream_t stream) {
    static int grid = 0;
    if (grid == 0) {
        if (n_in != 22 || in_sizes[0] != MTOK * DM || out_size != MTOK * DM || ws_size < WS_END) {
            fprintf(stderr, "kernel_launch: unexpected problem (n_in %d, in0 %d, out %d, ws %zu, need %zu); nothing launched\n", n_in, n_in > 0 ? in_sizes[0] : -1, out_size, ws_size, (size_t)WS_END); grid = -1; return; }
        int dev = 0, cus = 0, per_cu = 0;
        if (hipGetDevice(&dev) != hipSuccess || hipDeviceGetAttribute(&cus, hipDeviceAttributeMultiprocessorCount, dev) != hipSuccess) { fprintf(stderr, "kernel_launch: device query failed\n"); grid = -1; return; }
        if (hipFuncSetAttribute((const void*)hybrid_fwd, hipFuncAttributeMaxDynamicSharedMemorySize, LDS_BYTES) != hipSuccess) { fprintf(stderr, "kernel_launch: hipFuncSetAttribute failed\n"); grid = -1; return; }
        if (hipOccupancyMaxActiveBlocksPerMultiprocessor(&per_cu, (const void*)hybrid_fwd, NTHR, LDS_BYTES) != hipSuccess || per_cu < 1) {
            fprintf(stderr, "kernel_launch: occupancy query reports %d workgroups per CU; nothing launched\n", per_cu); (void)hipGetLastError(); grid = -1; return; }
        grid = cus;
    }
    if (grid < 0) return;
    if (hipMemsetAsync((char*)d_ws + WS_CTL, 0, CTL_ZERO_BYTES, stream) != hipSuccess) { fprintf(stderr, "kernel_launch: memset failed\n"); return; }
    Args a{};
    const float** pp = (const float**)&a.p;
    for (int i = 0; i < 22; ++i) pp[i] = (const float*)d_in[i];
    a.p.out = (float*)d_out; a.p.ws = (unsigned char*)d_ws;
#if MK_N_LAUNCHES == 1
    a.p.ph_lo = 0; a.p.ph_hi = N_PHASES; a.li = 0; a.pad = 0;
    hipLaunchKernelGGL(hybrid_fwd, dim3(grid), dim3(NTHR), LDS_BYTES, stream, a);
    { const hipError_t le = hipPeekAtLastError(); if (le != hipSuccess) fprintf(stderr, "kernel_launch: launch failed: %s\n", hipGetErrorName(le)); }
#else
    for (int k = 0; k < N_PHASES; ++k) { a.p.ph_lo = k; a.p.ph_hi = k + 1; a.li = k; a.pad = 0;
        hipLaunchKernelGGL(hybrid_fwd, dim3(grid), dim3(NTHR), LDS_BYTES, stream, a);
        const hipError_t le = hipPeekAtLastError(); if (le != hipSuccess) { fprintf(stderr, "kernel_launch: launch %d failed: %s\n", k, hipGetErrorName(le)); break; } }
#endif
}
```

Baseline: 6.617 ms.

## Fold RMSNorm into GEMM epilogues via row sum-of-squares and pre-scaled weights

```diff
diff --git a/kernel.hip b/kernel.hip
--- a/kernel.hip
+++ b/kernel.hip
@@ -69,51 +69,58 @@
     __device__ __forceinline__ void done(const Unit&) const {}
 };
 __device__ __forceinline__ unsigned cvt_pk_bf16(float lo, float hi) { unsigned r; asm volatile("v_cvt_pk_bf16_f32 %0, %1, %2" : "=v"(r) : "v"(lo), "v"(hi)); return r; }
-
-struct EpiBf16 {
+constexpr float RMS_EPS = 1e-6f, RMS_INV_D = 1.0f / 4096.0f;
+
+template <bool SCALE> struct EpiBf16 {
     static constexpr bool PERM = true, AFTER_DRAIN = false;
-    bf16_t* O; int ldc;
+    bf16_t* O; int ldc; const float* ssq;
     __device__ __forceinline__ void operator()(const f32x4 (&acc)[2][2][4][2], const Unit& u, int wr, int wc, int fr, int fq) const {
         const int row0 = u.pm * BM + wr * 64 + fr, col0 = u.pn * BM + wc * 32 + 8 * fq;
 #pragma unroll
         for (int ai = 0; ai < 2; ++ai)
 #pragma unroll
-            for (int m = 0; m < 4; ++m) { bf16_t* rowp = O + (size_t)(row0 + ai * HALF + m * 16) * ldc + col0;
-#pragma unroll
-                for (int bj = 0; bj < 2; ++bj) { const f32x4 v0 = acc[ai][bj][m][0], v1 = acc[ai][bj][m][1];
+            for (int m = 0; m < 4; ++m) { const int row = row0 + ai * HALF + m * 16; bf16_t* rowp = O + (size_t)row * ldc + col0;
+                float rs = 1.0f; if (SCALE) rs = __builtin_amdgcn_rsqf(ssq[row] * RMS_INV_D + RMS_EPS);
+#pragma unroll
+                for (int bj = 0; bj < 2; ++bj) { const f32x4 v0 = acc[ai][bj][m][0] * rs, v1 = acc[ai][bj][m][1] * rs;
                     u32x4 w; w.x = cvt_pk_bf16(v0[0], v0[1]); w.y = cvt_pk_bf16(v0[2], v0[3]); w.z = cvt_pk_bf16(v1[0], v1[1]); w.w = cvt_pk_bf16(v1[2], v1[3]);
                     *(u32x4*)(rowp + bj * HALF) = w; } }
     }
 };
 struct EpiRes {
     static constexpr bool PERM = false, AFTER_DRAIN = false;
-    const float* base; float* out; int ldc;
+    const float* base; float* out; int ldc; bf16_t* hb; float* ssq;
     __device__ __forceinline__ void operator()(const f32x4 (&acc)[2][2][4][2], const Unit& u, int wr, int wc, int fr, int fq) const {
         const int row0 = u.pm * BM + wr * 64 + fr, col0 = u.pn * BM + wc * 32 + 4 * fq;
 #pragma unroll
         for (int ai = 0; ai < 2; ++ai)
 #pragma unroll
-            for (int m = 0; m < 4; ++m) { const size_t off = (size_t)(row0 + ai * HALF + m * 16) * ldc + col0;
+            for (int m = 0; m < 4; ++m) { const int row = row0 + ai * HALF + m * 16; const size_t off = (size_t)row * ldc + col0; float q = 0.f;
 #pragma unroll
                 for (int bj = 0; bj < 2; ++bj)
 #pragma unroll
-                    for (int n = 0; n < 2; ++n) { const f32x4 bs = *(const f32x4*)(base + off + bj * HALF + n * 16); *(f32x4*)(out + off + bj * HALF + n * 16) = bs + acc[ai][bj][m][n]; }
+                    for (int n = 0; n < 2; ++n) { const f32x4 bs = *(const f32x4*)(base + off + bj * HALF + n * 16); const f32x4 v = bs + acc[ai][bj][m][n]; *(f32x4*)(out + off + bj * HALF + n * 16) = v;
+                        q += (v[0] * v[0] + v[1] * v[1]) + (v[2] * v[2] + v[3] * v[3]);
+                        if (hb) { u32x2 w; w.x = cvt_pk_bf16(v[0], v[1]); w.y = cvt_pk_bf16(v[2], v[3]); *(u32x2*)(hb + off + bj * HALF + n * 16) = w; } }
+                q += __shfl_xor(q, 16); q += __shfl_xor(q, 32);
+                if (fq == 0) atomicAdd(ssq + row, q);
                 asm volatile("" ::: "memory"); }
     }
 };
 struct EpiSwiGLU {
     static constexpr bool PERM = true, AFTER_DRAIN = false;
-    bf16_t* O; int ldc;
+    bf16_t* O; int ldc; const float* ssq;
     __device__ __forceinline__ void operator()(const f32x4 (&acc)[2][2][4][2], const Unit& u, int wr, int wc, int fr, int fq) const {
         const int row0 = u.pm * BM + wr * 64 + fr, col0 = u.pn * HALF + wc * 32 + 8 * fq;
 #pragma unroll
         for (int ai = 0; ai < 2; ++ai)
 #pragma unroll
-            for (int m = 0; m < 4; ++m) { bf16_t* rowp = O + (size_t)(row0 + ai * HALF + m * 16) * ldc + col0; float a[8];
+            for (int m = 0; m < 4; ++m) { const int row = row0 + ai * HALF + m * 16; bf16_t* rowp = O + (size_t)row * ldc + col0; float a[8];
+                const float rs = __builtin_amdgcn_rsqf(ssq[row] * RMS_INV_D + RMS_EPS);
 #pragma unroll
                 for (int n = 0; n < 2; ++n)
 #pragma unroll
-                    for (int i = 0; i < 4; ++i) { const float g = acc[ai][0][m][n][i], up = acc[ai][1][m][n][i]; a[4 * n + i] = g * up * __builtin_amdgcn_rcpf(1.0f + __expf(-g)); }
+                    for (int i = 0; i < 4; ++i) { const float g = acc[ai][0][m][n][i] * rs, up = acc[ai][1][m][n][i] * rs; a[4 * n + i] = g * up * __builtin_amdgcn_rcpf(1.0f + __expf(-g)); }
                 u32x4 w; w.x = cvt_pk_bf16(a[0], a[1]); w.y = cvt_pk_bf16(a[2], a[3]); w.z = cvt_pk_bf16(a[4], a[5]); w.w = cvt_pk_bf16(a[6], a[7]);
                 *(u32x4*)rowp = w; }
     }
@@ -313,7 +320,7 @@
 constexpr size_t WS_ACT = WS_PROJ;
 constexpr size_t WS_SMALL32 = 1208 * MiB, WS_CF = 1209 * MiB, WS_QT = 1210 * MiB, WS_KDT = 1226 * MiB, WS_PM = 1242 * MiB, WS_GDEC = 1246 * MiB, WS_ORAW = 1247 * MiB, WS_SSQ = 1311 * MiB;
 constexpr size_t WS_END = 1313 * MiB;
-constexpr int CW_BAR = 4096;
+constexpr int CW_BAR = 4096, CW_SSQ = 131072;
 
 constexpr int RING_BYTES = 131072;
 constexpr int LDSCTL_OFF = RING_BYTES, MISC_OFF = LDSCTL_OFF + 320;
@@ -326,22 +333,23 @@
     float* out; unsigned char* ws; int ph_lo, ph_hi;
 };
 
-__device__ __forceinline__ void tr_item(const float* W, int ldn, int K, int n_src0, bf16_t* WT, int row_dst0, LAS float* scr, int kb, int lane) {
-    const int k0 = 64 * kb;
+__device__ __forceinline__ void tr_item(const float* W, int ldn, int K, int n_src0, bf16_t* WT, int row_dst0, LAS float* scr, int kb, int lane, const float* gain = nullptr) {
+    const int k0 = 64 * kb, c = lane & 7;
+    f32x4 g0 = {1.f, 1.f, 1.f, 1.f}, g1 = {1.f, 1.f, 1.f, 1.f};
+    if (gain) { g0 = *(const f32x4*)(gain + k0 + 8 * c); g1 = *(const f32x4*)(gain + k0 + 8 * c + 4); }
 #pragma unroll 8
     for (int i = 0; i < 32; ++i) { const int kk = 2 * i + (lane >> 5); scr[kk * 33 + (lane & 31)] = W[(size_t)(k0 + kk) * ldn + n_src0 + (lane & 31)]; }
     LDS_WAIT(); asm volatile("" ::: "memory");
-    const int c = lane & 7;
 #pragma unroll
     for (int j = 0; j < 4; ++j) { const int n = (lane >> 3) + 8 * j; const LAS float* s = scr + (8 * c) * 33 + n;
-        u32x4 o; o.x = cvt_pk_bf16(s[0 * 33], s[1 * 33]); o.y = cvt_pk_bf16(s[2 * 33], s[3 * 33]); o.z = cvt_pk_bf16(s[4 * 33], s[5 * 33]); o.w = cvt_pk_bf16(s[6 * 33], s[7 * 33]);
+        u32x4 o; o.x = cvt_pk_bf16(s[0 * 33] * g0.x, s[1 * 33] * g0.y); o.y = cvt_pk_bf16(s[2 * 33] * g0.z, s[3 * 33] * g0.w); o.z = cvt_pk_bf16(s[4 * 33] * g1.x, s[5 * 33] * g1.y); o.w = cvt_pk_bf16(s[6 * 33] * g1.z, s[7 * 33] * g1.w);
         *(u32x4*)(WT + (size_t)(row_dst0 + n) * K + k0 + 8 * c) = o; }
     LDS_WAIT(); asm volatile("" ::: "memory");
 }
-#define TR_JOB(W_, ldn_, K_, nsrc0_, ncols_, WT_, rdst0_) { constexpr int nnb_ = (ncols_) / 32, nit_ = ((K_) / 64) * nnb_; \
-    if (r < nit_) { const int kb_ = r / nnb_, nb_ = r % nnb_; tr_item((W_), (ldn_), (K_), (nsrc0_) + 32 * nb_, (WT_), (rdst0_) + 32 * nb_, scr, kb_, lane); continue; } r -= nit_; }
-#define TR_JOB_GU(W_, WT_, off_) { constexpr int nnb_ = DFF / 32, nit_ = (DM / 64) * nnb_; \
-    if (r < nit_) { const int kb_ = r / nnb_, nb_ = r % nnb_, c0_ = 32 * nb_; tr_item((W_), DFF, DM, c0_, (WT_), 256 * (c0_ / 128) + (c0_ % 128) + (off_), scr, kb_, lane); continue; } r -= nit_; }
+#define TR_JOB(W_, ldn_, K_, nsrc0_, ncols_, WT_, rdst0_, gain_) { constexpr int nnb_ = (ncols_) / 32, nit_ = ((K_) / 64) * nnb_; \
+    if (r < nit_) { const int kb_ = r / nnb_, nb_ = r % nnb_; tr_item((W_), (ldn_), (K_), (nsrc0_) + 32 * nb_, (WT_), (rdst0_) + 32 * nb_, scr, kb_, lane, (gain_)); continue; } r -= nit_; }
+#define TR_JOB_GU(W_, WT_, off_, gain_) { constexpr int nnb_ = DFF / 32, nit_ = (DM / 64) * nnb_; \
+    if (r < nit_) { const int kb_ = r / nnb_, nb_ = r % nnb_, c0_ = 32 * nb_; tr_item((W_), DFF, DM, c0_, (WT_), 256 * (c0_ / 128) + (c0_ % 128) + (off_), scr, kb_, lane, (gain_)); continue; } r -= nit_; }
 
 __device__ __forceinline__ void rms_row_bf16(const float* xrow, const float* g, bf16_t* orow, int lane) {
     const f32x4* xr = (const f32x4*)xrow + lane; const f32x4* gr = (const f32x4*)g + lane;
@@ -362,6 +370,13 @@
     f32x4* o = (f32x4*)orow + lane;
 #pragma unroll
     for (int j = 0; j < 16; ++j) { const f32x4 gg = gr[64 * j]; o[64 * j] = v[j] * rstd * gg; }
+}
+__device__ __forceinline__ void phase_final_norm(const float* H, const float* ssq, const float* g, float* out, int gw, int ngw, int lane) {
+    const f32x4* gr = (const f32x4*)g + lane;
+    for (int m = gw; m < MTOK; m += ngw) { const float rstd = 1.0f / sqrtf(ssq[m] * (1.0f / DM) + EPS);
+        const f32x4* xr = (const f32x4*)(H + (size_t)m * DM) + lane; f32x4* o = (f32x4*)(out + (size_t)m * DM) + lane;
+#pragma unroll
+        for (int j = 0; j < 16; ++j) o[64 * j] = xr[64 * j] * rstd * gr[64 * j]; }
 }
 __device__ __forceinline__ void phase_rms_bf16(const float* src, const float* g, bf16_t* dst, int gw, int ngw, int lane) {
     for (int m = gw; m < MTOK; m += ngw) rms_row_bf16(src + (size_t)m * DM, g, dst + (size_t)m * DM, lane);
@@ -377,17 +392,17 @@
     constexpr int NITEMS = 2 * I_AB + 2 * I_SQ + I_CD + 4 * I_GU + 2 * I_DN + I_RG;
     for (int it = gw; it < NITEMS; it += ngw) {
         int r = it;
-        TR_JOB(p.ab_w_in, AB_IN, DM, 0, 6144, WAB_IN, 0)
-        TR_JOB(p.ab_w_in, AB_IN, DM, 6160, 6144, WAB_IN, 6144)
-        TR_JOB(p.ab_w_out, DM, DM, 0, DM, WAB_OUT, 0)
-        TR_JOB_GU(p.ffn_w_gate, WGU0, 0)
-        TR_JOB_GU(p.ffn_w_up, WGU0, 128)
-        TR_JOB(p.ffn_w_down, DM, DFF, 0, DM, WDN0, 0)
-        TR_JOB(p.cd_w_in, CD_IN, DM, 0, CD_IN, WCD_IN, 0)
-        TR_JOB(p.cd_w_out, DM, DM, 0, DM, WCD_OUT, 0)
-        TR_JOB_GU(p.ffn_w_gate + (size_t)DM * DFF, WGU1, 0)
-        TR_JOB_GU(p.ffn_w_up + (size_t)DM * DFF, WGU1, 128)
-        TR_JOB(p.ffn_w_down + (size_t)DFF * DM, DM, DFF, 0, DM, WDN1, 0)
+        TR_JOB(p.ab_w_in, AB_IN, DM, 0, 6144, WAB_IN, 0, nullptr)
+        TR_JOB(p.ab_w_in, AB_IN, DM, 6160, 6144, WAB_IN, 6144, nullptr)
+        TR_JOB(p.ab_w_out, DM, DM, 0, DM, WAB_OUT, 0, nullptr)
+        TR_JOB_GU(p.ffn_w_gate, WGU0, 0, p.norm_ffn)
+        TR_JOB_GU(p.ffn_w_up, WGU0, 128, p.norm_ffn)
+        TR_JOB(p.ffn_w_down, DM, DFF, 0, DM, WDN0, 0, nullptr)
+        TR_JOB(p.cd_w_in, CD_IN, DM, 0, CD_IN, WCD_IN, 0, p.norm_mix + DM)
+        TR_JOB(p.cd_w_out, DM, DM, 0, DM, WCD_OUT, 0, nullptr)
+        TR_JOB_GU(p.ffn_w_gate + (size_t)DM * DFF, WGU1, 0, p.norm_ffn + DM)
+        TR_JOB_GU(p.ffn_w_up + (size_t)DM * DFF, WGU1, 128, p.norm_ffn + DM)
+        TR_JOB(p.ffn_w_down + (size_t)DFF * DM, DM, DFF, 0, DM, WDN1, 0, nullptr)
         {
             const int mat = r / 32, rr = r % 32, kb_ = rr / 8, nb_ = rr % 8;
             const float* W = (mat < 8 ? p.rg_w_x : p.rg_w_a) + (size_t)(mat & 7) * 65536;
@@ -725,33 +740,53 @@
 }
 
 constexpr int RG_XPITCH = 528;
-constexpr int RG_XC = 0, RG_GX = 128 * RG_XPITCH, RG_GA = RG_GX + 128 * 32 * 4, RG_HB = RG_GA + 128 * 32 * 4;
-__device__ __forceinline__ float gelu_tanh(float x) { const float u = 0.7978845608028654f * (x + 0.044715f * x * x * x); const float e = __expf(2.0f * u); const float th = 1.0f - 2.0f / (e + 1.0f); return 0.5f * x * (1.0f + th); }
+constexpr int RG_XC = 0, RG_GX = 128 * RG_XPITCH, RG_GA = RG_GX + 128 * 32 * 4, RG_HB = RG_GA + 128 * 32 * 4, RG_CW = RG_HB + 128 * 32 * 4, RG_SPL = RG_CW + 5 * 256 * 4;
+__device__ __forceinline__ float gelu_tanh(float x) { const float u = 0.7978845608028654f * (x + 0.044715f * x * x * x); const float e = __expf(2.0f * u); const float th = 1.0f - 2.0f * __builtin_amdgcn_rcpf(e + 1.0f); return 0.5f * x * (1.0f + th); }
+__device__ __forceinline__ void rg_load_raw(const bf16_t* PROJ, size_t rowb, int T0, int tg, int cb, int cc, u32x4 (&raw)[11]) {
+    const bf16_t* base = PROJ + (rowb + T0 + 8 * tg) * CD_IN + PJ_RX + cb + 8 * cc;
+#pragma unroll
+    for (int i = 0; i < 11; ++i) { const int t = T0 + 8 * tg - 3 + i; if (t >= 0) raw[i] = *(const u32x4*)(base + (ptrdiff_t)(i - 3) * CD_IN); else raw[i] = (u32x4){0u, 0u, 0u, 0u}; }
+}
 __device__ __forceinline__ void phase_rg(const Params& p, LAS unsigned char* lds, int wave, int lane) {
     const unsigned char* ws = p.ws;
     const bf16_t* PROJ = (const bf16_t*)(ws + WS_PROJ); const bf16_t* WRG = (const bf16_t*)(ws + WS_WRG); bf16_t* O = (bf16_t*)(p.ws + WS_O);
     const int tid = threadIdx.x, h = lane >> 5, l31 = lane & 31;
-    LAS float* GX = (LAS float*)(lds + RG_GX); LAS float* GA = (LAS float*)(lds + RG_GA); LAS float* HB = (LAS float*)(lds + RG_HB);
+    LAS float* GX = (LAS float*)(lds + RG_GX); LAS float* GA = (LAS float*)(lds + RG_GA); LAS float* HB = (LAS float*)(lds + RG_HB); LAS float* CW = (LAS float*)(lds + RG_CW); LAS float* SPL = (LAS float*)(lds + RG_SPL);
+    const int cc = tid & 31, tg = tid >> 5;
+    const int et = tid >> 2, ej = (tid & 3) * 8;
     for (int unit = blockIdx.x; unit < NB * 8 * 8; unit += gridDim.x) {
         const int b = unit >> 6, g = (unit >> 3) & 7, js = unit & 7, cb = 256 * g, c0 = cb + 32 * js;
+        const size_t rowb = (size_t)b * SEQ;
         const int gate = wave >> 2, ti = wave & 3;
         bf16x8 wf[16];
         { const bf16_t* wp = WRG + ((size_t)(gate * 8 + g) * 256 + 32 * js + l31) * 256 + 8 * h;
 #pragma unroll
           for (int s = 0; s < 16; ++s) wf[s] = *(const bf16x8*)(wp + 16 * s); }
         const float gbias = (gate ? p.rg_b_a : p.rg_b_x)[c0 + l31];
-        const int ci = tid & 255, th = tid >> 8;
-        const float cw0 = p.rg_conv_w[0 * 2048 + cb + ci], cw1 = p.rg_conv_w[1 * 2048 + cb + ci], cw2 = p.rg_conv_w[2 * 2048 + cb + ci], cw3 = p.rg_conv_w[3 * 2048 + cb + ci], cbias = p.rg_conv_b[cb + ci];
-        const float lam = p.rg_lambda[c0 + l31]; const float spl = fmaxf(-lam, 0.f) + log1pf(expf(-fabsf(lam)));
+        for (int i = tid; i < 5 * 256; i += NTHR) { const int j = i >> 8, c = i & 255; CW[i] = j < 4 ? p.rg_conv_w[j * 2048 + cb + c] : p.rg_conv_b[cb + c]; }
+        if (tid < 32) { const float lam = p.rg_lambda[c0 + tid]; SPL[tid] = -8.0f * LOG2E * (fmaxf(-lam, 0.f) + log1pf(expf(-fabsf(lam)))); }
+        u32x4 raw[11];
+        rg_load_raw(PROJ, rowb, 0, tg, cb, cc, raw);
         float hstate = 0.f;
+        __syncthreads();
         for (int tt = 0; tt < SEQ / 128; ++tt) {
-            const int T0 = 128 * tt; const size_t R0 = (size_t)b * SEQ + T0;
-            { const int t0 = 64 * th; const bf16_t* rx = PROJ + (R0 + t0) * CD_IN + PJ_RX + cb + ci;
-              float x0 = 0.f, x1 = 0.f, x2 = 0.f;
-              if (T0 + t0 >= 3) { x0 = bf2f(rx[-3 * (ptrdiff_t)CD_IN]); x1 = bf2f(rx[-2 * (ptrdiff_t)CD_IN]); x2 = bf2f(rx[-1 * (ptrdiff_t)CD_IN]); }
-#pragma unroll 8
-              for (int t = 0; t < 64; ++t) { const float x3 = bf2f(rx[(size_t)t * CD_IN]); const float xc = cbias + cw0 * x0 + cw1 * x1 + cw2 * x2 + cw3 * x3;
-                  *(LAS bf16_t*)(lds + RG_XC + (t0 + t) * RG_XPITCH + 2 * ci) = f2bf(xc); x0 = x1; x1 = x2; x2 = x3; } }
+            const int T0 = 128 * tt; const size_t R0 = rowb + T0;
+            const u32x4 ryraw = *(const u32x4*)(PROJ + (R0 + et) * CD_IN + PJ_RY + c0 + ej);
+            { float w0[8], w1[8], w2[8], w3[8], bb[8];
+#pragma unroll
+              for (int q = 0; q < 2; ++q) { const f32x4 a0 = *(const LAS f32x4*)(CW + 0 * 256 + 8 * cc + 4 * q), a1 = *(const LAS f32x4*)(CW + 1 * 256 + 8 * cc + 4 * q), a2 = *(const LAS f32x4*)(CW + 2 * 256 + 8 * cc + 4 * q),
+                                                          a3 = *(const LAS f32x4*)(CW + 3 * 256 + 8 * cc + 4 * q), a4 = *(const LAS f32x4*)(CW + 4 * 256 + 8 * cc + 4 * q);
+#pragma unroll
+                  for (int e = 0; e < 4; ++e) { w0[4 * q + e] = a0[e]; w1[4 * q + e] = a1[e]; w2[4 * q + e] = a2[e]; w3[4 * q + e] = a3[e]; bb[4 * q + e] = a4[e]; } }
+#pragma unroll
+              for (int i = 0; i < 8; ++i) { float xo[8];
+#pragma unroll
+                  for (int e2 = 0; e2 < 4; ++e2) { const unsigned r0 = raw[i][e2], r1 = raw[i + 1][e2], r2 = raw[i + 2][e2], r3 = raw[i + 3][e2];
+                      xo[2 * e2] = bb[2 * e2] + w0[2 * e2] * bflo(r0) + w1[2 * e2] * bflo(r1) + w2[2 * e2] * bflo(r2) + w3[2 * e2] * bflo(r3);
+                      xo[2 * e2 + 1] = bb[2 * e2 + 1] + w0[2 * e2 + 1] * bfhi(r0) + w1[2 * e2 + 1] * bfhi(r1) + w2[2 * e2 + 1] * bfhi(r2) + w3[2 * e2 + 1] * bfhi(r3); }
+                  u32x4 o; o.x = cvt_pk_bf16(xo[0], xo[1]); o.y = cvt_pk_bf16(xo[2], xo[3]); o.z = cvt_pk_bf16(xo[4], xo[5]); o.w = cvt_pk_bf16(xo[6], xo[7]);
+                  *(LAS u32x4*)(lds + RG_XC + (8 * tg + i) * RG_XPITCH + 16 * cc) = o; } }
+            if (tt + 1 < SEQ / 128) rg_load_raw(PROJ, rowb, T0 + 128, tg, cb, cc, raw);
             __syncthreads();
             { f32x16 acc; for (int i = 0; i < 16; ++i) acc[i] = 0.f;
               const LAS unsigned char* ap = lds + RG_XC + (32 * ti + l31) * RG_XPITCH + 16 * h;
@@ -759,34 +794,49 @@
               for (int s = 0; s < 16; ++s) { const bf16x8 a = *(const LAS bf16x8*)(ap + 32 * s); acc = MFMA32(a, wf[s], acc); }
               LAS float* gout = gate ? GA : GX;
 #pragma unroll
-              for (int r = 0; r < 16; ++r) { const float v = acc[r] + gbias; gout[(32 * ti + crow(r, h)) * 32 + l31] = 1.0f / (1.0f + __expf(-v)); } }
+              for (int r = 0; r < 16; ++r) { const float v = acc[r] + gbias; gout[(32 * ti + crow(r, h)) * 32 + l31] = __builtin_amdgcn_rcpf(1.0f + __expf(-v)); } }
             __syncthreads();
-            { const int jj = tid & 31, tq = tid >> 5;
-              const float lamj = p.rg_lambda[c0 + jj]; const float splj = fmaxf(-lamj, 0.f) + log1pf(expf(-fabsf(lamj)));
-#pragma unroll
-              for (int i = 0; i < 8; ++i) { const int t = tq * 8 + i; const float ga = GA[t * 32 + jj], gx = GX[t * 32 + jj];
-                  const float la = -8.0f * ga * splj; const float a = expf(la); const float mult = sqrtf(-expm1f(2.0f * la));
-                  const float xc = bf2f(*(const LAS bf16_t*)(lds + RG_XC + t * RG_XPITCH + 2 * (32 * js + jj)));
-                  GA[t * 32 + jj] = a; GX[t * 32 + jj] = mult * gx * xc; } }
+            { const u32x4 xr = *(const LAS u32x4*)(lds + RG_XC + et * RG_XPITCH + 2 * (32 * js + ej));
+              const float xc[8] = {bflo(xr.x), bfhi(xr.x), bflo(xr.y), bfhi(xr.y), bflo(xr.z), bfhi(xr.z), bflo(xr.w), bfhi(xr.w)};
+#pragma unroll
+              for (int q = 0; q < 2; ++q) { f32x4 ga = *(const LAS f32x4*)(GA + et * 32 + ej + 4 * q), gx = *(const LAS f32x4*)(GX + et * 32 + ej + 4 * q); const f32x4 sp = *(const LAS f32x4*)(SPL + ej + 4 * q);
+#pragma unroll
+                  for (int e = 0; e < 4; ++e) { const float a = __builtin_amdgcn_exp2f(ga[e] * sp[e]); const float mult = sqrtf(fmaxf(1.0f - a * a, 0.f)); ga[e] = a; gx[e] = mult * gx[e] * xc[4 * q + e]; }
+                  *(LAS f32x4*)(GA + et * 32 + ej + 4 * q) = ga; *(LAS f32x4*)(GX + et * 32 + ej + 4 * q) = gx; } }
             __syncthreads();
             if (wave == 0 && lane < 32) {
-#pragma unroll 8
+#pragma unroll 16
                 for (int t = 0; t < 128; ++t) { hstate = GA[t * 32 + lane] * hstate + GX[t * 32 + lane]; HB[t * 32 + lane] = hstate; } }
             __syncthreads();
-            { const int jj = tid & 31, tq = tid >> 5;
-#pragma unroll
-              for (int i = 0; i < 8; ++i) { const int t = tq * 8 + i; const float ry = bf2f(PROJ[(R0 + t) * CD_IN + PJ_RY + c0 + jj]);
-                  O[(R0 + t) * DM + c0 + jj] = f2bf(HB[t * 32 + jj] * gelu_tanh(ry)); } }
-        }
-        (void)spl; (void)lam;
-        __syncthreads();
-    }
-}
-
+            { const float ry[8] = {bflo(ryraw.x), bfhi(ryraw.x), bflo(ryraw.y), bfhi(ryraw.y), bflo(ryraw.z), bfhi(ryraw.z), bflo(ryraw.w), bfhi(ryraw.w)};
+              const f32x4 h0 = *(const LAS f32x4*)(HB + et * 32 + ej), h1 = *(const LAS f32x4*)(HB + et * 32 + ej + 4);
+              u32x4 o; o.x = cvt_pk_bf16(h0.x * gelu_tanh(ry[0]), h0.y * gelu_tanh(ry[1])); o.y = cvt_pk_bf16(h0.z * gelu_tanh(ry[2]), h0.w * gelu_tanh(ry[3]));
+              o.z = cvt_pk_bf16(h1.x * gelu_tanh(ry[4]), h1.y * gelu_tanh(ry[5])); o.w = cvt_pk_bf16(h1.z * gelu_tanh(ry[6]), h1.w * gelu_tanh(ry[7]));
+              *(u32x4*)(O + (R0 + et) * DM + c0 + ej) = o; }
+        }
+        __syncthreads();
+    }
+}
+
+#ifndef REP_P0
+#define REP_P0 1
+#endif
+#ifndef REP_GEMM
+#define REP_GEMM 1
+#endif
+#ifndef REP_MIX0
+#define REP_MIX0 1
+#endif
+#ifndef REP_MIX1
+#define REP_MIX1 1
+#endif
+#ifndef REP_RMS
+#define REP_RMS 1
+#endif
 #ifndef MK_N_LAUNCHES
 #define MK_N_LAUNCHES 1
 #endif
-constexpr int N_PHASES = 19;
+constexpr int N_PHASES = 16;
 struct Args { Params p; int li, pad; };
 
 __device__ __forceinline__ void attn_phase_fox(const Params& p, LAS unsigned char* lds, int wave, int lane) {
@@ -808,53 +858,61 @@
 template <int layer>
 __device__ __forceinline__ void layer_phases(const Params& p, LAS unsigned char* lds, const XcdBarrier& bar, int lo, int hi, int G, int gw, int ngw, int wave, int lane) {
     unsigned char* ws = p.ws;
-    bf16_t* U = (bf16_t*)(ws + WS_U); bf16_t* PROJ = (bf16_t*)(ws + WS_PROJ); bf16_t* O = (bf16_t*)(ws + WS_O); float* H = (float*)(ws + WS_H); bf16_t* ACT = (bf16_t*)(ws + WS_ACT);
+    bf16_t* U = (bf16_t*)(ws + WS_U); bf16_t* PROJ = (bf16_t*)(ws + WS_PROJ); bf16_t* O = (bf16_t*)(ws + WS_O); float* H = (float*)(ws + WS_H); bf16_t* ACT = (bf16_t*)(ws + WS_ACT); float* SSQ = (float*)(ws + WS_CTL) + CW_SSQ;
 #define IN(k) (lo <= (k) && (k) < hi)
 #define SEAM(k) do { if ((k) + 1 < hi) xcd_barrier(bar); } while (0)
-        constexpr int kb = 1 + 9 * layer;
+        constexpr int kb = 1 + 7 * layer;
         if (IN(kb)) {
             if (layer == 0) {
                 pg8::Gemm g{U, (const bf16_t*)(ws + WS_WAB_IN), MTOK, AB_MAIN, DM}; pg8::StaticOrder S; S.init(MTOK, AB_MAIN, G, (int)blockIdx.x);
-                pg8::EpiBf16 E{PROJ, AB_MAIN};
-                pg8::gemm_phase<pg8::EpiBf16, pg8::StaticOrder, true, true>(lds, g, S, E);
-                __syncthreads();
+                pg8::EpiBf16<false> E{PROJ, AB_MAIN, nullptr};
+                for (int rep = 0; rep < REP_GEMM; ++rep) { pg8::gemm_phase<pg8::EpiBf16<false>, pg8::StaticOrder, true, true>(lds, g, S, E); __syncthreads(); }
                 phase_small32(p, lds, wave, lane);
             } else {
                 pg8::Gemm g{U, (const bf16_t*)(ws + WS_WCD_IN), MTOK, CD_IN, DM}; pg8::StaticOrder S; S.init(MTOK, CD_IN, G, (int)blockIdx.x);
-                pg8::EpiBf16 E{PROJ, CD_IN};
-                pg8::gemm_phase<pg8::EpiBf16, pg8::StaticOrder, true, true>(lds, g, S, E);
+                pg8::EpiBf16<true> E{PROJ, CD_IN, SSQ + 1 * MTOK};
+                for (int rep = 0; rep < REP_GEMM; ++rep) { pg8::gemm_phase<pg8::EpiBf16<true>, pg8::StaticOrder, true, true>(lds, g, S, E); __syncthreads(); }
             }
             SEAM(kb);
         }
-        if (layer == 0 && IN(kb + 1)) { phase_fox_cumsum(p, gw, ngw, lane); phase_gla_pre(p, lds, wave, lane); SEAM(kb + 1); }
+        if (layer == 0 && IN(kb + 1)) { for (int rep = 0; rep < (REP_MIX0 == 5 ? 2 : 1); ++rep) { phase_fox_cumsum(p, gw, ngw, lane); phase_gla_pre(p, lds, wave, lane); } SEAM(kb + 1); }
         if (IN(kb + 2)) {
-            if (layer == 0) { phase_gla_seq(p, lds, wave, lane); __syncthreads(); attn_phase_fox(p, lds, wave, lane); }
-            else { phase_rg(p, lds, wave, lane); __syncthreads(); attn_phase_sb(p, lds, wave, lane); }
+            if (layer == 0) { phase_gla_seq(p, lds, wave, lane); __syncthreads(); attn_phase_fox(p, lds, wave, lane); __syncthreads();
+#if REP_MIX0 == 3
+ attn_phase_fox(p, lds, wave, lane); __syncthreads();
+#endif
+#if REP_MIX0 == 4
+ phase_gla_seq(p, lds, wave, lane); __syncthreads();
+#endif
+ }
+            else { phase_rg(p, lds, wave, lane); __syncthreads(); attn_phase_sb(p, lds, wave, lane); __syncthreads();
+#if REP_MIX1 == 2
+ phase_rg(p, lds, wave, lane); __syncthreads(); attn_phase_sb(p, lds, wave, lane); __syncthreads();
+#endif
+#if REP_MIX1 == 3
+ phase_rg(p, lds, wave, lane); __syncthreads();
+#endif
+ }
             SEAM(kb + 2);
         }
-        if (layer == 0 && IN(kb + 3)) { phase_gla_post(p, gw, ngw, lane); SEAM(kb + 3); }
+        if (layer == 0 && IN(kb + 3)) { for (int rep = 0; rep < (REP_MIX0 == 6 ? 2 : 1); ++rep) phase_gla_post(p, gw, ngw, lane); SEAM(kb + 3); }
         if (IN(kb + 4)) {
             pg8::Gemm g{O, (const bf16_t*)(ws + (layer ? WS_WCD_OUT : WS_WAB_OUT)), MTOK, DM, DM}; pg8::StaticOrder S; S.init(MTOK, DM, G, (int)blockIdx.x);
-            pg8::EpiRes E{layer ? (const float*)H : p.x, H, DM};
+            pg8::EpiRes E{layer ? (const float*)H : p.x, H, DM, U, SSQ + (2 * layer) * MTOK};
             pg8::gemm_phase<pg8::EpiRes, pg8::StaticOrder, true, true>(lds, g, S, E);
             SEAM(kb + 4);
         }
-        if (IN(kb + 5)) { phase_rms_bf16(H, p.norm_ffn + layer * DM, U, gw, ngw, lane); SEAM(kb + 5); }
+        if (IN(kb + 5)) {
+            pg8::Gemm g{U, (const bf16_t*)(ws + (layer ? WS_WGU1 : WS_WGU0)), MTOK, 2 * DFF, DM}; pg8::StaticOrder S; S.init(MTOK, 2 * DFF, G, (int)blockIdx.x);
+            pg8::EpiSwiGLU E{ACT, DFF, SSQ + (2 * layer) * MTOK};
+            for (int rep = 0; rep < REP_GEMM; ++rep) { pg8::gemm_phase<pg8::EpiSwiGLU, pg8::StaticOrder, true, true>(lds, g, S, E); __syncthreads(); }
+            SEAM(kb + 5);
+        }
         if (IN(kb + 6)) {
-            pg8::Gemm g{U, (const bf16_t*)(ws + (layer ? WS_WGU1 : WS_WGU0)), MTOK, 2 * DFF, DM}; pg8::StaticOrder S; S.init(MTOK, 2 * DFF, G, (int)blockIdx.x);
-            pg8::EpiSwiGLU E{ACT, DFF};
-            pg8::gemm_phase<pg8::EpiSwiGLU, pg8::StaticOrder, true, true>(lds, g, S, E);
+            pg8::Gemm g{ACT, (const bf16_t*)(ws + (layer ? WS_WDN1 : WS_WDN0)), MTOK, DM, DFF}; pg8::StaticOrder S; S.init(MTOK, DM, G, (int)blockIdx.x);
+            pg8::EpiRes E{H, H, DM, layer ? (bf16_t*)nullptr : U, SSQ + (2 * layer + 1) * MTOK};
+            pg8::gemm_phase<pg8::EpiRes, pg8::StaticOrder, true, true>(lds, g, S, E);
             SEAM(kb + 6);
-        }
-        if (IN(kb + 7)) {
-            pg8::Gemm g{ACT, (const bf16_t*)(ws + (layer ? WS_WDN1 : WS_WDN0)), MTOK, DM, DFF}; pg8::StaticOrder S; S.init(MTOK, DM, G, (int)blockIdx.x);
-            pg8::EpiRes E{H, H, DM};
-            pg8::gemm_phase<pg8::EpiRes, pg8::StaticOrder, true, true>(lds, g, S, E);
-            SEAM(kb + 7);
-        }
-        if (IN(kb + 8)) {
-            if (layer == 0) { phase_rms_bf16(H, p.norm_mix + DM, U, gw, ngw, lane); SEAM(kb + 8); }
-            else { for (int m = gw; m < MTOK; m += ngw) rms_row_f32(H + (size_t)m * DM, p.final_norm, p.out + (size_t)m * DM, lane); }
         }
 #undef IN
 #undef SEAM
@@ -873,10 +931,11 @@
     const int lo = p.ph_lo, hi = p.ph_hi;
 #define IN(k) (lo <= (k) && (k) < hi)
 #define SEAM(k) do { if ((k) + 1 < hi) xcd_barrier(bar); } while (0)
-    if (IN(0)) { phase_p0(p, lds, gw, ngw, wave, lane); __syncthreads(); SEAM(0); }
+    if (IN(0)) { for (int rep = 0; rep < REP_P0; ++rep) { phase_p0(p, lds, gw, ngw, wave, lane); __syncthreads(); } SEAM(0); }
 
     layer_phases<0>(p, lds, bar, lo, hi, G, gw, ngw, wave, lane);
     layer_phases<1>(p, lds, bar, lo, hi, G, gw, ngw, wave, lane);
+    if (IN(15)) phase_final_norm((const float*)(p.ws + WS_H), (const float*)(p.ws + WS_CTL) + CW_SSQ + 3 * MTOK, p.final_norm, p.out, gw, ngw, lane);
 #undef IN
 #undef SEAM
 }
```

Result: faster. 6.354 ms (-4.0%).
